# Kernel optimization log

Hardware: AMD Instinct MI355X
Metric: run time of the kernel (lower is better)

## Reference

```python
"""Hybrid streaming-encoder trunk: DEPTH pre-norm residual layers over all SEQ frames.

Even layers: one combined input projection whose columns are split between two
parallel head groups,
  (A) chunked gMLP spatial gating over 128-frame blocks (8 groups), and
  (B) gated depthwise short convolution of width 3 (8 channel groups),
whose outputs are concatenated and mapped by one output projection.
Odd layers: multi-head latent attention (low-rank q / kv latents, decoupled rotary
key shared by all heads) under the block-causal chunk mask.
Every layer then cross-attends (4 heads) into 256 memory tokens and applies a
squared-ReLU MLP. A final RMSNorm closes the trunk.

Inputs : x (BATCH, SEQ, D_MODEL) f32, mem (BATCH, N_MEM, D_MODEL) f32,
         positions (BATCH, SEQ) int32 absolute stream frame indices, plus weights.
Output : (BATCH, SEQ, D_MODEL).
"""
import jax
import jax.numpy as jnp
from jax import lax

D_MODEL = 2048
BATCH = 16
SEQ = 2048
DEPTH = 4

CHUNK = 64
N_MEM = 256
RMS_EPS = 1e-6
MAX_STREAM_CHUNKS = 1024

GMLP_BLOCK = 128
A_WIDTH = D_MODEL // 2
A_GROUPS = 8
A_GROUP_DIM = A_WIDTH // A_GROUPS

B_WIDTH = D_MODEL - A_WIDTH
CONV_WIDTH = 3
AB_IN = 2 * A_WIDTH + 3 * B_WIDTH

C_HEADS = D_MODEL // 128
C_NOPE = 128
C_ROPE = 64
C_V = 128
C_Q_RANK = 512
C_KV_RANK = 256
C_IN = C_Q_RANK + C_KV_RANK + C_ROPE
ROPE_THETA = 10000.0
Q_BLOCK = 128

MEM_HEADS = 4
MEM_HEAD_DIM = D_MODEL // MEM_HEADS

D_FF = 4 * D_MODEL

N_EVEN = (DEPTH + 1) // 2
N_ODD = DEPTH // 2


def rmsnorm(x, g):
    xf = x.astype(jnp.float32)
    y = xf * lax.rsqrt(jnp.mean(xf * xf, axis=-1, keepdims=True) + RMS_EPS)
    return (y * g.astype(jnp.float32)).astype(x.dtype)


def gmlp_spatial_gate(u, v, v_norm_g, w_s, b_s):
    bsz, seq, _ = u.shape
    nb = seq // GMLP_BLOCK
    vg = v.reshape(bsz, seq, A_GROUPS, A_GROUP_DIM)
    vg = rmsnorm(vg, v_norm_g.reshape(A_GROUPS, A_GROUP_DIM))
    vg = vg.reshape(bsz, nb, GMLP_BLOCK, A_GROUPS, A_GROUP_DIM)
    cid = jnp.arange(GMLP_BLOCK) // CHUNK
    mask = (cid[None, :] <= cid[:, None]).astype(w_s.dtype)
    w = w_s * mask[None]
    mixed = jnp.einsum('gij,bnjgc->bnigc', w, vg) + b_s.T[None, None, :, :, None]
    return u * mixed.reshape(bsz, seq, A_WIDTH)


def gated_short_conv(bg, cg, h, conv_w):
    z = cg * h
    seq = z.shape[1]
    zp = jnp.pad(z, ((0, 0), (CONV_WIDTH - 1, 0), (0, 0)))
    conv = sum(conv_w[k] * zp[:, k:k + seq] for k in range(CONV_WIDTH))
    return bg * conv


def mixer_gmlp_conv(xn, w_in, v_norm_g, w_s, b_s, conv_w, w_out):
    z = xn @ w_in
    u, v, bg, cg, h = jnp.split(
        z, [A_WIDTH, 2 * A_WIDTH, 2 * A_WIDTH + B_WIDTH, 2 * A_WIDTH + 2 * B_WIDTH], axis=-1)
    y_a = gmlp_spatial_gate(jax.nn.gelu(u), jax.nn.gelu(v), v_norm_g, w_s, b_s)
    y_b = gated_short_conv(bg, cg, h, conv_w)
    return jnp.concatenate([y_a, y_b], axis=-1) @ w_out


def rope_tables(positions):
    inv = ROPE_THETA ** (-jnp.arange(0, C_ROPE, 2, dtype=jnp.float32) / C_ROPE)
    ang = positions.astype(jnp.float32)[..., None] * inv
    return jnp.cos(ang), jnp.sin(ang)


def apply_rope(x, cos, sin):
    half = x.shape[-1] // 2
    x1 = x[..., :half].astype(jnp.float32)
    x2 = x[..., half:].astype(jnp.float32)
    return jnp.concatenate([x1 * cos - x2 * sin, x2 * cos + x1 * sin], axis=-1).astype(x.dtype)


def mixer_mla(xn, positions, w_in, q_norm_g, kv_norm_g, w_uq, w_ukv, w_out):
    bsz, seq, _ = xn.shape
    z = xn @ w_in
    c_q, c_kv, k_rope = jnp.split(z, [C_Q_RANK, C_Q_RANK + C_KV_RANK], axis=-1)
    q = (rmsnorm(c_q, q_norm_g) @ w_uq).reshape(bsz, seq, C_HEADS, C_NOPE + C_ROPE)
    kv = (rmsnorm(c_kv, kv_norm_g) @ w_ukv).reshape(bsz, seq, C_HEADS, C_NOPE + C_V)
    cos, sin = rope_tables(positions)
    q_nope = q[..., :C_NOPE]
    q_rope = apply_rope(q[..., C_NOPE:], cos[:, :, None], sin[:, :, None])
    k_nope = kv[..., :C_NOPE]
    v = kv[..., C_NOPE:]
    k_rope = apply_rope(k_rope, cos, sin)
    scale = (C_NOPE + C_ROPE) ** -0.5
    chunk_id = jnp.arange(seq) // CHUNK
    outs = []
    for qb in range(seq // Q_BLOCK):
        q0, q1 = qb * Q_BLOCK, (qb + 1) * Q_BLOCK
        s = (jnp.einsum('bqhd,bkhd->bhqk', q_nope[:, q0:q1], k_nope[:, :q1])
             + jnp.einsum('bqhr,bkr->bhqk', q_rope[:, q0:q1], k_rope[:, :q1]))
        s = s.astype(jnp.float32) * scale
        mask = chunk_id[None, :q1] <= chunk_id[q0:q1, None]
        s = jnp.where(mask[None, None], s, -jnp.inf)
        p = jax.nn.softmax(s, axis=-1).astype(v.dtype)
        outs.append(jnp.einsum('bhqk,bkhd->bqhd', p, v[:, :q1]))
    o = jnp.concatenate(outs, axis=1).reshape(bsz, seq, C_HEADS * C_V)
    return o @ w_out


def mem_cross_attention(xn, memn, wq, wk, wv, wo):
    bsz, seq, _ = xn.shape
    n_mem = memn.shape[1]
    q = (xn @ wq).reshape(bsz, seq, MEM_HEADS, MEM_HEAD_DIM)
    k = (memn @ wk).reshape(bsz, n_mem, MEM_HEADS, MEM_HEAD_DIM)
    v = (memn @ wv).reshape(bsz, n_mem, MEM_HEADS, MEM_HEAD_DIM)
    s = jnp.einsum('bqhd,bmhd->bhqm', q, k).astype(jnp.float32) * (MEM_HEAD_DIM ** -0.5)
    p = jax.nn.softmax(s, axis=-1).astype(v.dtype)
    o = jnp.einsum('bhqm,bmhd->bqhd', p, v).reshape(bsz, seq, D_MODEL)
    return o @ wo


def squared_relu_mlp(xn, w1, w2):
    h = jax.nn.relu(xn @ w1)
    return (h * h) @ w2


def _normal(key, shape, scale):
    return jax.random.normal(key, shape, jnp.float32) * scale


def _gain(key, shape):
    return 1.0 + 0.02 * jax.random.normal(key, shape, jnp.float32)


def setup_inputs(seed: int = 0) -> dict:
    key = jax.random.key(seed)
    ks = jax.random.split(key, 26)
    d = D_MODEL
    offset = jax.random.randint(ks[2], (BATCH, 1), 0, MAX_STREAM_CHUNKS, dtype=jnp.int32) * CHUNK
    positions = offset + jnp.arange(SEQ, dtype=jnp.int32)[None, :]
    return {
        'x': _normal(ks[0], (BATCH, SEQ, d), 1.0),
        'mem': _normal(ks[1], (BATCH, N_MEM, d), 1.0),
        'positions': positions,
        'norm_mix_g': _gain(ks[3], (DEPTH, d)),
        'norm_mem_q_g': _gain(ks[4], (DEPTH, d)),
        'norm_mem_kv_g': _gain(ks[5], (DEPTH, d)),
        'norm_ffn_g': _gain(ks[6], (DEPTH, d)),
        'final_norm_g': _gain(ks[7], (d,)),
        'ab_w_in': _normal(ks[8], (N_EVEN, d, AB_IN), d ** -0.5),
        'a_v_norm_g': _gain(ks[9], (N_EVEN, A_WIDTH)),
        'a_w_s': _normal(ks[10], (N_EVEN, A_GROUPS, GMLP_BLOCK, GMLP_BLOCK), GMLP_BLOCK ** -0.5),
        'a_b_s': _gain(ks[11], (N_EVEN, A_GROUPS, GMLP_BLOCK)),
        'b_conv_w': _normal(ks[12], (N_EVEN, CONV_WIDTH, B_WIDTH), CONV_WIDTH ** -0.5),
        'ab_w_out': _normal(ks[13], (N_EVEN, A_WIDTH + B_WIDTH, d), (A_WIDTH + B_WIDTH) ** -0.5),
        'c_w_in': _normal(ks[14], (N_ODD, d, C_IN), d ** -0.5),
        'c_q_norm_g': _gain(ks[15], (N_ODD, C_Q_RANK)),
        'c_kv_norm_g': _gain(ks[16], (N_ODD, C_KV_RANK)),
        'c_w_uq': _normal(ks[17], (N_ODD, C_Q_RANK, C_HEADS * (C_NOPE + C_ROPE)), C_Q_RANK ** -0.5),
        'c_w_ukv': _normal(ks[18], (N_ODD, C_KV_RANK, C_HEADS * (C_NOPE + C_V)), C_KV_RANK ** -0.5),
        'c_w_out': _normal(ks[19], (N_ODD, C_HEADS * C_V, d), (C_HEADS * C_V) ** -0.5),
        'm_wq': _normal(ks[20], (DEPTH, d, d), d ** -0.5),
        'm_wk': _normal(ks[21], (DEPTH, d, d), d ** -0.5),
        'm_wv': _normal(ks[22], (DEPTH, d, d), d ** -0.5),
        'm_wo': _normal(ks[23], (DEPTH, d, d), d ** -0.5),
        'f_w1': _normal(ks[24], (DEPTH, d, D_FF), d ** -0.5),
        'f_w2': _normal(ks[25], (DEPTH, D_FF, d), D_FF ** -0.5),
    }


def reference(x, mem, positions, norm_mix_g, norm_mem_q_g, norm_mem_kv_g, norm_ffn_g,
              final_norm_g, ab_w_in, a_v_norm_g, a_w_s, a_b_s, b_conv_w, ab_w_out,
              c_w_in, c_q_norm_g, c_kv_norm_g, c_w_uq, c_w_ukv, c_w_out,
              m_wq, m_wk, m_wv, m_wo, f_w1, f_w2):
    for layer in range(DEPTH):
        xn = rmsnorm(x, norm_mix_g[layer])
        if layer % 2 == 0:
            e = layer // 2
            x = x + mixer_gmlp_conv(xn, ab_w_in[e], a_v_norm_g[e], a_w_s[e], a_b_s[e],
                                    b_conv_w[e], ab_w_out[e])
        else:
            o = layer // 2
            x = x + mixer_mla(xn, positions, c_w_in[o], c_q_norm_g[o], c_kv_norm_g[o],
                              c_w_uq[o], c_w_ukv[o], c_w_out[o])
        x = x + mem_cross_attention(rmsnorm(x, norm_mem_q_g[layer]),
                                    rmsnorm(mem, norm_mem_kv_g[layer]),
                                    m_wq[layer], m_wk[layer], m_wv[layer], m_wo[layer])
        x = x + squared_relu_mlp(rmsnorm(x, norm_ffn_g[layer]), f_w1[layer], f_w2[layer])
    return rmsnorm(x, final_norm_g)
```

## Files before the change

### kernel.hip

```cpp
#include <hip/hip_runtime.h>
#include <cstdio>
#include <cstdint>
#include <cmath>

#ifndef PHM
#define PHM 0xFFFFF
#endif
#ifndef MK_PER_PHASE
#define MK_PER_PHASE 0
#endif

namespace pg8 {
#define PG8_LAS __attribute__((address_space(3)))
typedef unsigned short bf16_t;
typedef short bf16x8 __attribute__((ext_vector_type(8)));
typedef float f32x4 __attribute__((ext_vector_type(4)));
typedef unsigned u32x4 __attribute__((ext_vector_type(4)));
constexpr int BM = 256, BK = 64, HALF = 128, HTB = HALF * BK * 2, STAGE_BYTES = 8 * HTB, NXCD = 8, WGM = 8;

__host__ __device__ __forceinline__ int lds_byte(int r, int c) { const int st = (r >> 4) * 2 + (c >> 5), rr = r & 15, cc = c & 31, ob = rr * 64 + cc * 2; return st * 1024 + (ob ^ (((ob >> 9) & 1) << 5)); }
__host__ __device__ __forceinline__ void stage_rc(int b, int& R, int& C) { const int st = b / 1024, sb = b % 1024, swz = sb ^ (((sb >> 9) & 1) << 5); R = (st >> 1) * 16 + swz / 64; C = (st & 1) * 32 + (swz % 64) / 2; }
__host__ __device__ __forceinline__ int perm32(int rho) { const int n = rho >> 4, i = rho & 15; return 8 * (i >> 2) + 4 * n + (i & 3); }

struct Unit { int pm, pn, z0, z1; };
struct Gemm { const bf16_t* A; const bf16_t* Bt; int lda, ldb, K, nM, nN, nZ0, nZ1; long aZ0, aZ1, bZ0, bZ1; };

struct Order {
    int nN, nwg, G, c, lgM, lgZ0, mN;
    __device__ __forceinline__ void init(const Gemm& g, int G_, int c_) { nN = g.nN; nwg = g.nM * g.nZ0 * g.nZ1 * g.nN; G = G_; c = c_;
        lgM = 31 - __builtin_clz(g.nM); lgZ0 = 31 - __builtin_clz(g.nZ0); mN = ((1 << 20) + g.nN - 1) / g.nN; }
    __device__ __forceinline__ bool next(int i, Unit& u) const {
        const int L = i * G + c; if (L >= nwg) return false;
        const int wgid = (L & 7) * (nwg >> 3) + (L >> 3);
        const int w8 = wgid >> 3, gid = (int)(((unsigned)w8 * (unsigned)mN) >> 20);
        const int gm = gid * 8 + (wgid & 7); u.pn = w8 - gid * nN;
        u.pm = gm & ((1 << lgM) - 1); const int z = gm >> lgM; u.z0 = z & ((1 << lgZ0) - 1); u.z1 = z >> lgZ0; return true;
    }
};

__device__ __forceinline__ unsigned cvt_pk_bf16(float lo, float hi) { unsigned r; asm volatile("v_cvt_pk_bf16_f32 %0, %1, %2" : "=v"(r) : "v"(lo), "v"(hi)); return r; }

enum { EP_BF16 = 0, EP_RELU2 = 1, EP_RESID = 2, EP_F32S = 3 };
template <int MODE> struct Epi {
    static constexpr bool PERM = (MODE == EP_BF16 || MODE == EP_RELU2);
    void* out; const float* src; int ldc, rM, rZ0, rZ1, cZ0, cZ1; float scale;
    __device__ __forceinline__ void operator()(const f32x4 (&acc)[2][2][4][2], const Unit& u, int wr, int wc, int fr, int fq) const {
        const int row0 = u.pm * rM + u.z0 * rZ0 + u.z1 * rZ1 + wr * 64 + fr;
        const int colb = u.pn * BM + u.z0 * cZ0 + u.z1 * cZ1 + wc * 32;
        if constexpr (PERM) {
            bf16_t* O = (bf16_t*)out; const int col0 = colb + 8 * fq;
#pragma unroll
            for (int ai = 0; ai < 2; ++ai)
#pragma unroll
                for (int m = 0; m < 4; ++m) { bf16_t* rowp = O + (size_t)(row0 + ai * HALF + m * 16) * ldc + col0;
#pragma unroll
                    for (int bj = 0; bj < 2; ++bj) { f32x4 v0 = acc[ai][bj][m][0], v1 = acc[ai][bj][m][1];
                        if constexpr (MODE == EP_RELU2) {
#pragma unroll
                            for (int j = 0; j < 4; ++j) { const float a = fmaxf(v0[j], 0.f), b = fmaxf(v1[j], 0.f); v0[j] = a * a; v1[j] = b * b; } }
                        u32x4 w; w.x = cvt_pk_bf16(v0[0], v0[1]); w.y = cvt_pk_bf16(v0[2], v0[3]); w.z = cvt_pk_bf16(v1[0], v1[1]); w.w = cvt_pk_bf16(v1[2], v1[3]);
                        *(u32x4*)(rowp + bj * HALF) = w; } }
        } else {
            float* C = (float*)out; const int col0 = colb + 4 * fq;
#pragma unroll
            for (int ai = 0; ai < 2; ++ai)
#pragma unroll
                for (int m = 0; m < 4; ++m) { const size_t off = (size_t)(row0 + ai * HALF + m * 16) * ldc + col0;
#pragma unroll
                    for (int bj = 0; bj < 2; ++bj)
#pragma unroll
                        for (int n = 0; n < 2; ++n) {
                            if constexpr (MODE == EP_RESID) { const f32x4 bs = *(const f32x4*)(src + off + bj * HALF + n * 16); *(f32x4*)(C + off + bj * HALF + n * 16) = bs + acc[ai][bj][m][n]; }
                            else { *(f32x4*)(C + off + bj * HALF + n * 16) = acc[ai][bj][m][n] * scale; } }
                    if constexpr (MODE == EP_RESID) asm volatile("" ::: "memory"); }
        }
    }
};

template <class EpiT, bool ALIGN_EPI>
__device__ __forceinline__ void gemm_phase(PG8_LAS unsigned char* lds, const Gemm g, const Order& S, const EpiT& E) {
    int tid = threadIdx.x; asm volatile("" : "+v"(tid));
    const int wid = __builtin_amdgcn_readfirstlane(tid >> 6), lane = tid & 63, wr = wid >> 2, wc = wid & 3, fr = lane & 15, fq = lane >> 4;
    const int K = g.K, nt = K / BK;
    unsigned voffA[2], voffB[2];
#pragma unroll
    for (int i = 0; i < 2; ++i) { int R, C; stage_rc(tid * 16 + i * 8192, R, C); const int Rb = EpiT::PERM ? ((R & ~31) + perm32(R & 31)) : R;
        voffA[i] = (unsigned)(R * g.lda + C) * 2u; voffB[i] = (unsigned)(Rb * g.ldb + C) * 2u; }
    const size_t kstep = (size_t)(BK * 2);
    const size_t hstepA = (size_t)HALF * g.lda * 2, hstepB = (size_t)HALF * g.ldb * 2;
    const unsigned ldsw = (unsigned)wid * 1024u;
    const int aoff = lds_byte(wr * 64 + fr, fq * 8), boff = lds_byte(wc * 32 + fr, fq * 8);
#define PG8_SA(b, h) (((b) * 2 + (h)) * HTB)
#define PG8_SB(b, h) ((4 + (b) * 2 + (h)) * HTB)
#define PG8_STAGE(bufoff, gbase, voff) do { _Pragma("unroll") for (int _i = 0; _i < 2; ++_i) \
        __builtin_amdgcn_global_load_lds((const unsigned*)((const char*)(gbase) + (voff)[_i]), (PG8_LAS unsigned*)(lds + (bufoff) + ldsw + _i * 8192), 16, 0, 0); } while (0)
#define PG8_LDA(dst, b, h) do { _Pragma("unroll") for (int m = 0; m < 4; ++m) _Pragma("unroll") for (int k = 0; k < 2; ++k) dst[m][k] = *(const PG8_LAS bf16x8*)(lds + PG8_SA(b, h) + aoff + m * 2048 + k * 1024); } while (0)
#define PG8_LDB(dst, b, h) do { _Pragma("unroll") for (int n = 0; n < 2; ++n) _Pragma("unroll") for (int k = 0; k < 2; ++k) dst[n][k] = *(const PG8_LAS bf16x8*)(lds + PG8_SB(b, h) + boff + n * 2048 + k * 1024); } while (0)
#define PG8_MMA(ai, bj, At, Bt) do { __builtin_amdgcn_s_setprio(1); _Pragma("unroll") for (int m = 0; m < 4; ++m) _Pragma("unroll") for (int n = 0; n < 2; ++n) _Pragma("unroll") for (int k = 0; k < 2; ++k) \
        acc[ai][bj][m][n] = __builtin_amdgcn_mfma_f32_16x16x32_bf16(Bt[n][k], At[m][k], acc[ai][bj][m][n], 0, 0, 0); __builtin_amdgcn_s_setprio(0); } while (0)
#define PG8_WAIT_V(n) asm volatile("s_waitcnt vmcnt(" #n ")" ::: "memory")
#define PG8_WAIT_L(n) asm volatile("s_waitcnt lgkmcnt(" #n ")" ::: "memory")
#define PG8_BAR __builtin_amdgcn_s_barrier()
#define PG8_SCHED __builtin_amdgcn_sched_barrier(0)
#define PG8_TILEA(u) ((const char*)(g.A + (u).z0 * g.aZ0 + (u).z1 * g.aZ1 + (long)(u).pm * BM * g.lda))
#define PG8_TILEB(u) ((const char*)(g.Bt + (u).z0 * g.bZ0 + (u).z1 * g.bZ1 + (long)(u).pn * BM * g.ldb))
    Unit cur, nxt; int ui = 0;
    if (!S.next(0, cur)) return;
    f32x4 acc[2][2][4][2];
#pragma unroll
    for (int a = 0; a < 2; ++a)
#pragma unroll
        for (int b = 0; b < 2; ++b)
#pragma unroll
            for (int m = 0; m < 4; ++m)
#pragma unroll
                for (int n = 0; n < 2; ++n) acc[a][b][m][n] = (f32x4){0.f, 0.f, 0.f, 0.f};
    bf16x8 At[4][2], B0[2][2], B1[2][2];
    const char* cA = PG8_TILEA(cur); const char* cB = PG8_TILEB(cur);
    PG8_STAGE(PG8_SB(0, 0), cB, voffB); PG8_STAGE(PG8_SB(0, 1), cB + hstepB, voffB); PG8_STAGE(PG8_SA(0, 0), cA, voffA); PG8_STAGE(PG8_SA(0, 1), cA + hstepA, voffA);
    if (wr == 1) PG8_BAR;
    PG8_WAIT_V(2); PG8_BAR;
    PG8_STAGE(PG8_SB(1, 0), cB + kstep, voffB); PG8_STAGE(PG8_SA(1, 0), cA + kstep, voffA); PG8_STAGE(PG8_SB(1, 1), cB + hstepB + kstep, voffB);
    PG8_WAIT_V(6); PG8_BAR;
    for (;;) {
        const bool has_next = S.next(ui + 1, nxt);
        const char* nA = has_next ? PG8_TILEA(nxt) : cA; const char* nB = has_next ? PG8_TILEB(nxt) : cB;
        for (int t = 0; t < nt; t += 2) {
            const bool last = (t == nt - 2);
            const char* a1 = cA + (size_t)(t + 1) * kstep;
            const char* a2 = last ? nA : cA + (size_t)(t + 2) * kstep; const char* b2 = last ? nB : cB + (size_t)(t + 2) * kstep;
            const char* a3 = a2 + kstep; const char* b3 = b2 + kstep;
            PG8_LDB(B0, 0, 0); PG8_LDB(B1, 0, 1); PG8_SCHED; PG8_LDA(At, 0, 0); PG8_STAGE(PG8_SA(1, 1), a1 + hstepA, voffA);
            PG8_WAIT_V(8); PG8_WAIT_L(0); PG8_BAR; PG8_MMA(0, 0, At, B0); PG8_MMA(0, 1, At, B1); PG8_BAR; PG8_SCHED;
            PG8_LDA(At, 0, 1); PG8_STAGE(PG8_SB(0, 0), b2, voffB); PG8_STAGE(PG8_SB(0, 1), b2 + hstepB, voffB); PG8_STAGE(PG8_SA(0, 0), a2, voffA);
            PG8_WAIT_V(8); PG8_WAIT_L(0); PG8_BAR; PG8_MMA(1, 0, At, B0); PG8_MMA(1, 1, At, B1); PG8_BAR; PG8_SCHED;
            PG8_LDB(B0, 1, 0); PG8_LDB(B1, 1, 1); PG8_SCHED; PG8_LDA(At, 1, 0); PG8_STAGE(PG8_SA(0, 1), a2 + hstepA, voffA);
            PG8_WAIT_V(8); PG8_WAIT_L(0); PG8_BAR; PG8_MMA(0, 0, At, B0); PG8_MMA(0, 1, At, B1); PG8_BAR; PG8_SCHED;
            PG8_LDA(At, 1, 1); PG8_STAGE(PG8_SB(1, 0), b3, voffB); PG8_STAGE(PG8_SB(1, 1), b3 + hstepB, voffB); PG8_STAGE(PG8_SA(1, 0), a3, voffA);
            PG8_WAIT_V(8); PG8_WAIT_L(0); PG8_BAR; PG8_MMA(1, 0, At, B0); PG8_MMA(1, 1, At, B1); PG8_BAR; PG8_SCHED;
        }
        if constexpr (ALIGN_EPI) { if (wr == 0) PG8_BAR; }
        E(acc, cur, wr, wc, fr, fq);
        if (!has_next) break;
#pragma unroll
        for (int a = 0; a < 2; ++a)
#pragma unroll
            for (int b = 0; b < 2; ++b)
#pragma unroll
                for (int m = 0; m < 4; ++m)
#pragma unroll
                    for (int n = 0; n < 2; ++n) acc[a][b][m][n] = (f32x4){0.f, 0.f, 0.f, 0.f};
        cur = nxt; cA = nA; cB = nB; ++ui;
        if constexpr (ALIGN_EPI) { if (wr == 1) PG8_BAR; }
    }
    PG8_WAIT_V(0);
    if constexpr (!ALIGN_EPI) { if (wr == 0) PG8_BAR; }
    PG8_BAR;
#undef PG8_SA
#undef PG8_SB
#undef PG8_STAGE
#undef PG8_LDA
#undef PG8_LDB
#undef PG8_MMA
#undef PG8_WAIT_V
#undef PG8_WAIT_L
#undef PG8_BAR
#undef PG8_SCHED
#undef PG8_TILEA
#undef PG8_TILEB
}
}

constexpr int NWAVES = 8;
constexpr int BATCH = 16, SEQ = 2048, D = 2048, M = BATCH * SEQ, NMEM = 256, MMEM = BATCH * NMEM, DEPTH = 4;
constexpr int AB_IN = 5120, C_IN = 832, C_INP = 1024, DFF = 8192;
constexpr float RMS_EPS = 1e-6f;

constexpr size_t MiB = 1u << 20;
constexpr size_t WS_CTL = 0, CTL_ZERO_BYTES = 1 * MiB;
constexpr size_t WS_ROPE = 8 * MiB;
constexpr size_t WS_W = 16 * MiB;
constexpr size_t W_MIXA = 0, W_UQ = 4 * MiB, W_UK = 8 * MiB, W_UV = 9 * MiB, W_MIXB = 20 * MiB, W_WQ = 28 * MiB, W_WKV = 36 * MiB, W_WO = 52 * MiB, W_W1 = 60 * MiB, W_W2 = 92 * MiB;
constexpr size_t WS_XN = 144 * MiB;
constexpr size_t WS_BIG = 272 * MiB;
constexpr size_t B_Q = 0, B_KN = 192 * MiB, B_VT = 320 * MiB, B_CQN = 448 * MiB, B_CKVN = 480 * MiB, B_KR = 496 * MiB;
constexpr size_t B_S = 0, B_P = 128 * MiB;
constexpr size_t WS_WQKT = 784 * MiB, WS_VWOT = 848 * MiB, WS_KVM = 912 * MiB, WS_MEMN = 944 * MiB, WS_WSM = 960 * MiB, WS_END = 961 * MiB;
constexpr int CW_TMO = 0, CW_BAR = 4096;

constexpr int RING_OFF = 0, RING_BYTES = 131072;
constexpr int LDSCTL_OFF = RING_BYTES, MISC_OFF = LDSCTL_OFF + 320;
constexpr int LDS_BYTES = 147456;
constexpr int PTAB_OFF = LDSCTL_OFF + 512;
constexpr int INVF_OFF = LDSCTL_OFF + 1024;

#define LAS __attribute__((address_space(3)))
typedef unsigned short bf16;
typedef unsigned v4u __attribute__((ext_vector_type(4)));
typedef unsigned v2u __attribute__((ext_vector_type(2)));
typedef float f32x4 __attribute__((ext_vector_type(4)));
typedef short bf16x8 __attribute__((ext_vector_type(8)));
typedef short s16x4 __attribute__((ext_vector_type(4)));
#define LDS_WAIT() asm volatile("s_waitcnt lgkmcnt(0)" ::: "memory")

__device__ __forceinline__ float bf2f(unsigned short b) { return __uint_as_float(((unsigned)b) << 16); }
__device__ __forceinline__ float bflo(unsigned w) { return __uint_as_float(w << 16); }
__device__ __forceinline__ float bfhi(unsigned w) { return __uint_as_float(w & 0xffff0000u); }
__device__ __forceinline__ unsigned pk2(float lo, float hi) { return pg8::cvt_pk_bf16(lo, hi); }
__device__ __forceinline__ float gelu_tanh(float x) {
    const float y = 0.7978845608028654f * (x + 0.044715f * x * x * x);
    return x / (1.0f + __expf(-2.0f * y));
}

#define XB_TMO      128
#define XB_XCNT(j)  (256  + 64 * (j))
#define XB_XSUB(j)  (1280 + 64 * (j))
#define XB_XGEN(j)  (2304 + 64 * (j))
#define XB_TOP      3328
#define XB_TOPGEN   3392
#define XCD_BAR_WORDS 3456
#define XB_SPIN_CAP (1u << 18)
__device__ __forceinline__ unsigned xb_ld(unsigned* p)              { return __hip_atomic_load(p, __ATOMIC_RELAXED, __HIP_MEMORY_SCOPE_AGENT); }
__device__ __forceinline__ unsigned xb_add(unsigned* p, unsigned v) { return __hip_atomic_fetch_add(p, v, __ATOMIC_RELAXED, __HIP_MEMORY_SCOPE_AGENT); }
__device__ __forceinline__ unsigned xb_xcc_id() { return (unsigned)__builtin_amdgcn_s_getreg((3 << 11) | 20) & 0xFu; }
#define XB_SPIN(cond, bar) do { unsigned _sp = 0; while (cond) { __builtin_amdgcn_s_sleep(1); \
    if ((++_sp & 255u) == 0u) { if (xb_ld(&(bar)[XB_TMO])) break; if (_sp > XB_SPIN_CAP) { atomicAdd(&(bar)[XB_TMO], 1u); break; } } } } while (0)
struct XcdBarrier { unsigned* bar; unsigned x; volatile LAS unsigned* st; };
__device__ __forceinline__ XcdBarrier xcd_barrier_post(unsigned* bar, volatile LAS unsigned* st) {
    XcdBarrier b; b.bar = bar; b.x = xb_xcc_id(); b.st = st;
    if (threadIdx.x == 0) (void)xb_add(&bar[XB_XCNT(b.x)], 1u);
    return b;
}
__device__ __forceinline__ void xcd_barrier_complete(unsigned* bar, unsigned x, unsigned& nloc, unsigned& nx) {
    const unsigned G = gridDim.x * gridDim.y * gridDim.z;
    unsigned sum, cnt, mine, sp = 0u;
    for (;;) {
        sum = 0u; cnt = 0u; mine = 0u;
#pragma unroll
        for (unsigned j = 0; j < 16; ++j) { const unsigned c = xb_ld(&bar[XB_XCNT(j)]); sum += c; cnt += (c > 0u) ? 1u : 0u; mine = (j == x) ? c : mine; }
        if (sum == G) break;
        __builtin_amdgcn_s_sleep(1);
        if ((++sp & 255u) == 0u) { if (xb_ld(&bar[XB_TMO])) break; if (sp > XB_SPIN_CAP) { atomicAdd(&bar[XB_TMO], 1u); break; } }
    }
    nloc = mine > 0u ? mine : 1u; nx = cnt > 0u ? cnt : 1u;
}
__device__ __forceinline__ void xcd_barrier(const XcdBarrier& b) {
    asm volatile("s_waitcnt vmcnt(0)" ::: "memory");
    __syncthreads();
    if (threadIdx.x == 0) {
        unsigned* bar = b.bar;
        __builtin_amdgcn_s_waitcnt(0);
        unsigned nloc = b.st[0], nx = b.st[1];
        if (nloc == 0u) { xcd_barrier_complete(bar, b.x, nloc, nx); b.st[0] = nloc; b.st[1] = nx; }
        const unsigned old = xb_add(&bar[XB_XSUB(b.x)], 1u);
        const unsigned gen = old / nloc;
        if (old + 1u == (gen + 1u) * nloc) {
            __builtin_amdgcn_fence(__ATOMIC_RELEASE, "agent");
            asm volatile("s_waitcnt vmcnt(0)" ::: "memory");
            const unsigned og = xb_add(&bar[XB_TOP], 1u);
            const unsigned tg = og / nx;
            if (og + 1u == (tg + 1u) * nx) xb_add(&bar[XB_TOPGEN], 1u);
            else XB_SPIN(xb_ld(&bar[XB_TOPGEN]) == tg, bar);
            __builtin_amdgcn_fence(__ATOMIC_ACQUIRE, "agent");
            xb_add(&bar[XB_XGEN(b.x)], 1u);
            asm volatile("s_waitcnt vmcnt(0)" ::: "memory");
        } else {
            XB_SPIN(xb_ld(&bar[XB_XGEN(b.x)]) == gen, bar);
            __builtin_amdgcn_fence(__ATOMIC_ACQUIRE, "agent");
            asm volatile("s_waitcnt vmcnt(0)" ::: "memory");
        }
    }
    __syncthreads();
}

__device__ __forceinline__ float wave_sum(float v) {
#pragma unroll
    for (int o = 1; o < 64; o <<= 1) v += __shfl_xor(v, o);
    return v;
}
__device__ __forceinline__ float wave_max(float v) {
#pragma unroll
    for (int o = 1; o < 64; o <<= 1) v = fmaxf(v, __shfl_xor(v, o));
    return v;
}

__device__ __forceinline__ unsigned char* ldptr(LAS unsigned char* lds, int k) {
    const volatile LAS unsigned* p = (const volatile LAS unsigned*)(lds + PTAB_OFF) + 2 * k;
    const unsigned lo = __builtin_amdgcn_readfirstlane(p[0]), hi = __builtin_amdgcn_readfirstlane(p[1]);
    return (unsigned char*)(__attribute__((address_space(1))) unsigned char*)(((unsigned long long)hi << 32) | (unsigned long long)lo);
}
template <int MODE>
__device__ __forceinline__ void transpose_item(const float* W, int K, int N, bf16* WT, bf16* WT2, int row_off, LAS float* scr, int item, int lane) {
    const int nblk = N / 32, kb = item / nblk, nb = item % nblk, k0 = 64 * kb, n0 = 32 * nb;
#pragma unroll 8
    for (int i = 0; i < 32; ++i) { const int kk = 2 * i + (lane >> 5); scr[kk * 33 + (lane & 31)] = W[(size_t)(k0 + kk) * N + n0 + (lane & 31)]; }
    LDS_WAIT(); asm volatile("" ::: "memory");
    bf16* dst = WT; int r0 = row_off + n0;
    if (MODE == 1) { const int h = n0 >> 8, w = n0 & 255; if (w < 128) { dst = WT; r0 = h * 128 + w; } else { dst = WT2; r0 = h * 128 + w - 128; } }
    const int c = lane & 7;
#pragma unroll
    for (int j = 0; j < 4; ++j) { const int n = (lane >> 3) + 8 * j; const LAS float* s = scr + (8 * c) * 33 + n;
        v4u o; o.x = pk2(s[0 * 33], s[1 * 33]); o.y = pk2(s[2 * 33], s[3 * 33]); o.z = pk2(s[4 * 33], s[5 * 33]); o.w = pk2(s[6 * 33], s[7 * 33]);
        *(v4u*)(dst + (size_t)(r0 + n) * K + k0 + 8 * c) = o; }
    LDS_WAIT(); asm volatile("" ::: "memory");
}

__device__ __forceinline__ void norm_rows_bf16(const float* X, const float* gain, bf16* out, int nrows, int gw, int NGW, int lane) {
    for (int m = gw; m < nrows; m += NGW) {
        const f32x4* xr = (const f32x4*)(X + (size_t)m * D) + lane;
        f32x4 v[8]; float s = 0.f;
#pragma unroll
        for (int j = 0; j < 8; ++j) { v[j] = xr[64 * j]; s += (v[j].x * v[j].x + v[j].y * v[j].y) + (v[j].z * v[j].z + v[j].w * v[j].w); }
        const float r = 1.0f / sqrtf(wave_sum(s) * (1.0f / D) + RMS_EPS);
        v2u* o8 = (v2u*)(out + (size_t)m * D) + lane;
#pragma unroll
        for (int j = 0; j < 8; ++j) { const f32x4 gv = ((const f32x4*)gain)[lane + 64 * j]; v2u w; w.x = pk2(v[j].x * r * gv.x, v[j].y * r * gv.y); w.y = pk2(v[j].z * r * gv.z, v[j].w * r * gv.w); o8[64 * j] = w; }
    }
}

namespace att {
constexpr int KT_BYTES = 64 * 384, VROW = 144, VT_BYTES = 128 * VROW, BUF = KT_BYTES + VT_BYTES;
struct T { const bf16* Q; const bf16* KN; const bf16* KR; const bf16* VT; bf16* O; const float* rope; };
constexpr float QK_SCALE = 0.07216878364870322f;
constexpr float C2 = QK_SCALE * 1.4426950408889634f;

__device__ __forceinline__ void unit(LAS unsigned char* lds, const T& t, int b, int h, int u, int tid, int wave, int lane) {
    const int r = lane & 15, g = lane >> 4;
    const int q0 = 256 * u + 32 * wave, cq = q0 >> 6, ntiles = 4 * u + 4;
    const size_t rowb = (size_t)b * SEQ;
    bf16x8 qf[2][6];
#pragma unroll
    for (int qs = 0; qs < 2; ++qs) {
        const bf16* qp = t.Q + (rowb + q0 + 16 * qs + r) * 3072 + h * 192 + 8 * g;
#pragma unroll
        for (int s = 0; s < 6; ++s) qf[qs][s] = *(const bf16x8*)(qp + 32 * s);
        const float* rp = t.rope + (rowb + q0 + 16 * qs + r) * 64 + 8 * g;
        const f32x4 c0 = *(const f32x4*)rp, c1 = *(const f32x4*)(rp + 4), s0 = *(const f32x4*)(rp + 32), s1 = *(const f32x4*)(rp + 36);
        const float cs[8] = {c0.x, c0.y, c0.z, c0.w, c1.x, c1.y, c1.z, c1.w}, sn[8] = {s0.x, s0.y, s0.z, s0.w, s1.x, s1.y, s1.z, s1.w};
        bf16x8 x1 = qf[qs][4], x2 = qf[qs][5]; float o1[8], o2[8];
#pragma unroll
        for (int e = 0; e < 8; ++e) { const float a = bf2f((unsigned short)x1[e]), bb = bf2f((unsigned short)x2[e]); o1[e] = a * cs[e] - bb * sn[e]; o2[e] = bb * cs[e] + a * sn[e]; }
        v4u w1, w2; w1.x = pk2(o1[0], o1[1]); w1.y = pk2(o1[2], o1[3]); w1.z = pk2(o1[4], o1[5]); w1.w = pk2(o1[6], o1[7]);
        w2.x = pk2(o2[0], o2[1]); w2.y = pk2(o2[2], o2[3]); w2.z = pk2(o2[4], o2[5]); w2.w = pk2(o2[6], o2[7]);
        qf[qs][4] = __builtin_bit_cast(bf16x8, w1); qf[qs][5] = __builtin_bit_cast(bf16x8, w2);
    }
    v4u kreg[3], vreg[2];
#define ATT_LOAD(jt) do { int t2 = tid; asm volatile("" : "+v"(t2)); \
        _Pragma("unroll") for (int i = 0; i < 3; ++i) { const int ch = t2 + 512 * i, key = ch / 24, c16 = ch % 24; const size_t krow = rowb + (size_t)(jt) * 64 + key; \
            const bf16* sp = (c16 < 16) ? t.KN + krow * 2048 + h * 128 + c16 * 8 : t.KR + krow * 64 + (c16 - 16) * 8; kreg[i] = *(const v4u*)sp; } \
        _Pragma("unroll") for (int i = 0; i < 2; ++i) { const int ch = t2 + 512 * i, dv = ch >> 3, c16 = ch & 7; \
            vreg[i] = *(const v4u*)(t.VT + ((size_t)b * 2048 + h * 128 + dv) * 2048 + (jt) * 64 + c16 * 8); } } while (0)
#define ATT_STORE(bo) do { int t2 = tid; asm volatile("" : "+v"(t2)); \
        _Pragma("unroll") for (int i = 0; i < 3; ++i) { const int ch = t2 + 512 * i, key = ch / 24, c16 = ch % 24; *(LAS v4u*)(lds + (bo) + key * 384 + ((c16 ^ (key & 7)) << 4)) = kreg[i]; } \
        _Pragma("unroll") for (int i = 0; i < 2; ++i) { const int ch = t2 + 512 * i, dv = ch >> 3, c16 = ch & 7; *(LAS v4u*)(lds + (bo) + KT_BYTES + dv * VROW + c16 * 16) = vreg[i]; } } while (0)
    float mrow[2] = {-1e30f, -1e30f}, lsum[2] = {0.f, 0.f};
    f32x4 oacc[8][2];
#pragma unroll
    for (int tt = 0; tt < 8; ++tt) { oacc[tt][0] = (f32x4){0.f, 0.f, 0.f, 0.f}; oacc[tt][1] = (f32x4){0.f, 0.f, 0.f, 0.f}; }
    const int offE = (g ^ (r & 7)) << 4, offO = offE ^ 64;
    const int kbase = r * 384, vbase = KT_BYTES + r * VROW + 8 * g;

    ATT_LOAD(0); ATT_STORE(0);
    __syncthreads();
    for (int jt = 0; jt < ntiles; ++jt) {
        const int bo = (jt & 1) * BUF, bn = ((jt + 1) & 1) * BUF;
        const bool more = (jt + 1 < ntiles);
        if (more) ATT_LOAD(jt + 1);
        if (jt <= cq) {
            f32x4 sc[4][2];
#pragma unroll
            for (int kt = 0; kt < 4; ++kt) { sc[kt][0] = (f32x4){0.f, 0.f, 0.f, 0.f}; sc[kt][1] = (f32x4){0.f, 0.f, 0.f, 0.f}; }
#pragma unroll
            for (int kt = 0; kt < 4; ++kt)
#pragma unroll
                for (int s = 0; s < 6; ++s) {
                    const bf16x8 kf = *(const LAS bf16x8*)(lds + bo + kbase + kt * (16 * 384) + (s >> 1) * 128 + ((s & 1) ? offO : offE));
                    sc[kt][0] = __builtin_amdgcn_mfma_f32_16x16x32_bf16(kf, qf[0][s], sc[kt][0], 0, 0, 0);
                    sc[kt][1] = __builtin_amdgcn_mfma_f32_16x16x32_bf16(kf, qf[1][s], sc[kt][1], 0, 0, 0);
                }
            bf16x8 pf[2][2];
#pragma unroll
            for (int qs = 0; qs < 2; ++qs) {
                float mx = sc[0][qs][0];
#pragma unroll
                for (int kt = 0; kt < 4; ++kt)
#pragma unroll
                    for (int j = 0; j < 4; ++j) mx = fmaxf(mx, sc[kt][qs][j]);
                mx = fmaxf(mx, __shfl_xor(mx, 16)); mx = fmaxf(mx, __shfl_xor(mx, 32));
                const float mnew = fmaxf(mrow[qs], mx), alpha = __builtin_amdgcn_exp2f((mrow[qs] - mnew) * C2), mc = mnew * C2;
                mrow[qs] = mnew;
                float ps = 0.f; float p[4][4];
#pragma unroll
                for (int kt = 0; kt < 4; ++kt)
#pragma unroll
                    for (int j = 0; j < 4; ++j) { p[kt][j] = __builtin_amdgcn_exp2f(sc[kt][qs][j] * C2 - mc); ps += p[kt][j]; }
                lsum[qs] = lsum[qs] * alpha + ps;
#pragma unroll
                for (int s2 = 0; s2 < 2; ++s2) { v4u w; w.x = pk2(p[2 * s2][0], p[2 * s2][1]); w.y = pk2(p[2 * s2][2], p[2 * s2][3]); w.z = pk2(p[2 * s2 + 1][0], p[2 * s2 + 1][1]); w.w = pk2(p[2 * s2 + 1][2], p[2 * s2 + 1][3]);
                    pf[qs][s2] = __builtin_bit_cast(bf16x8, w); }
#pragma unroll
                for (int tt = 0; tt < 8; ++tt) oacc[tt][qs] = oacc[tt][qs] * alpha;
            }
#pragma unroll
            for (int tt = 0; tt < 8; ++tt)
#pragma unroll
                for (int s2 = 0; s2 < 2; ++s2) {
                    const v2u lo = *(const LAS v2u*)(lds + bo + vbase + tt * (16 * VROW) + s2 * 64);
                    const v2u hi = *(const LAS v2u*)(lds + bo + vbase + tt * (16 * VROW) + s2 * 64 + 32);
                    const v4u vv = {lo.x, lo.y, hi.x, hi.y}; const bf16x8 vf = __builtin_bit_cast(bf16x8, vv);
                    oacc[tt][0] = __builtin_amdgcn_mfma_f32_16x16x32_bf16(vf, pf[0][s2], oacc[tt][0], 0, 0, 0);
                    oacc[tt][1] = __builtin_amdgcn_mfma_f32_16x16x32_bf16(vf, pf[1][s2], oacc[tt][1], 0, 0, 0);
                }
        }
        if (more) ATT_STORE(bn);
        __syncthreads();
    }
#undef ATT_LOAD
#undef ATT_STORE
#pragma unroll
    for (int qs = 0; qs < 2; ++qs) {
        float l = lsum[qs]; l += __shfl_xor(l, 16); l += __shfl_xor(l, 32);
        const float inv = 1.0f / l;
        bf16* op = t.O + (rowb + q0 + 16 * qs + r) * 2048 + h * 128 + 4 * g;
#pragma unroll
        for (int tt = 0; tt < 8; ++tt) { const f32x4 o = oacc[tt][qs] * inv; v2u w; w.x = pk2(o.x, o.y); w.y = pk2(o.z, o.w); *(v2u*)(op + 16 * tt) = w; }
    }
}
}

struct Args {
    const float* in[26]; float* out; unsigned char* ws; int ph_lo, ph_hi; float inv_freq[32];
};
constexpr int PH_PER_LAYER = 16, PH_FINAL = DEPTH * PH_PER_LAYER, PH_TOTAL = PH_FINAL + 1;

__global__ void __launch_bounds__(NWAVES * 64, 2) trunk_fwd(Args args) {
    extern __shared__ __attribute__((aligned(16))) unsigned char lds_raw[];
    LAS unsigned char* lds = (LAS unsigned char*)lds_raw;
    volatile LAS unsigned* MISC = (volatile LAS unsigned*)(lds + MISC_OFF);
    const int wave = __builtin_amdgcn_readfirstlane((int)threadIdx.x >> 6);
    const int G = gridDim.x, cid = blockIdx.x;
    const int gw = cid * NWAVES + wave, NGW = G * NWAVES, GT = G * NWAVES * 64;
    for (int u = threadIdx.x; u < (LDS_BYTES - LDSCTL_OFF) / 4; u += NWAVES * 64) ((LAS unsigned*)(lds + LDSCTL_OFF))[u] = 0u;
    __syncthreads();
    if (threadIdx.x == 0) {
        LAS unsigned long long* pt = (LAS unsigned long long*)(lds + PTAB_OFF);
#pragma unroll
        for (int k = 0; k < 26; ++k) pt[k] = (unsigned long long)args.in[k];
        pt[26] = (unsigned long long)args.out; pt[27] = (unsigned long long)args.ws;
        LAS float* fv = (LAS float*)(lds + INVF_OFF);
#pragma unroll
        for (int k = 0; k < 32; ++k) fv[k] = args.inv_freq[k];
    }
    __syncthreads();
#if MK_PER_PHASE
#define GRID_BAR() do { } while (0)
#else
    (void)xcd_barrier_post((unsigned*)(args.ws + WS_CTL) + CW_BAR, MISC + 8);
#define GRID_BAR() do { XcdBarrier b_; b_.bar = (unsigned*)(ldptr(lds, 27) + WS_CTL) + CW_BAR; unsigned x_ = xb_xcc_id(); asm volatile("" : "+s"(x_)); b_.x = x_; b_.st = MISC + 8; xcd_barrier(b_); } while (0)
#endif
    const int lo = args.ph_lo, hi = args.ph_hi;
#define IN(k) (lo <= (k) && (k) < hi)
#define BOTH(k) (IN(k) && IN((k) + 1))
#define SEAM(k) do { if (BOTH(k)) GRID_BAR(); } while (0)
#define INP(k) ((const float*)ldptr(lds, (k)))
#define PHASE_IDS() int tid = threadIdx.x; asm volatile("" : "+v"(tid)); const int lane = tid & 63, gtid = cid * (NWAVES * 64) + tid; (void)lane; (void)gtid
#define PHASE_PTRS() PHASE_IDS(); unsigned char* ws = ldptr(lds, 27); float* X = (float*)ldptr(lds, 26); unsigned char* W = ws + WS_W; bf16* XN = (bf16*)(ws + WS_XN); unsigned char* BIG = ws + WS_BIG; (void)X; (void)W; (void)XN; (void)BIG

    for (int layer = 0; layer < DEPTH; ++layer) {
        const int pb = layer * PH_PER_LAYER;
        const bool odd = (layer & 1) != 0; const int eo = layer >> 1;

        if (((PHM >> 0) & 1) && IN(pb + 0)) {
            PHASE_PTRS();
            LAS float* scr = (LAS float*)(lds + RING_OFF + wave * 16384);
            bf16* W_mixa = (bf16*)(W + W_MIXA); bf16* W_mixb = (bf16*)(W + W_MIXB); bf16* W_wkv = (bf16*)(W + W_WKV);
            int it = gw;
#define TR_JOB(MODE, Wsrc, KK, NN, DST, DST2, ROWOFF) { const int n_items = ((KK) / 64) * ((NN) / 32); for (; it < n_items; it += NGW) transpose_item<MODE>((Wsrc), (KK), (NN), (DST), (DST2), (ROWOFF), scr, it, lane); it -= n_items; }
            if (!odd) {
                TR_JOB(0, INP(8) + (size_t)eo * D * AB_IN, D, AB_IN, W_mixa, W_mixa, 0);
                TR_JOB(0, INP(13) + (size_t)eo * D * D, D, D, W_mixb, W_mixb, 0);
            } else {
                TR_JOB(0, INP(14) + (size_t)eo * D * C_IN, D, C_IN, W_mixa, W_mixa, 0);
                TR_JOB(0, INP(17) + (size_t)eo * 512 * 3072, 512, 3072, (bf16*)(W + W_UQ), (bf16*)(W + W_UQ), 0);
                TR_JOB(1, INP(18) + (size_t)eo * 256 * 4096, 256, 4096, (bf16*)(W + W_UK), (bf16*)(W + W_UV), 0);
                TR_JOB(0, INP(19) + (size_t)eo * D * D, D, D, W_mixb, W_mixb, 0);
            }
            TR_JOB(0, INP(21) + (size_t)layer * D * D, D, D, W_wkv, W_wkv, 0);
            TR_JOB(0, INP(22) + (size_t)layer * D * D, D, D, W_wkv, W_wkv, D);
            TR_JOB(0, INP(23) + (size_t)layer * D * D, D, D, (bf16*)(W + W_WO), (bf16*)(W + W_WO), 0);
            TR_JOB(0, INP(24) + (size_t)layer * D * DFF, D, DFF, (bf16*)(W + W_W1), (bf16*)(W + W_W1), 0);
            TR_JOB(0, INP(25) + (size_t)layer * DFF * D, DFF, D, (bf16*)(W + W_W2), (bf16*)(W + W_W2), 0);
#undef TR_JOB
            {
                const float* wq = INP(20) + (size_t)layer * D * D; v4u* dst = (v4u*)(W + W_WQ);
                for (int i = gtid; i < D * D / 8; i += GT) { const f32x4 a = ((const f32x4*)wq)[2 * i], b = ((const f32x4*)wq)[2 * i + 1];
                    v4u o; o.x = pk2(a.x, a.y); o.y = pk2(a.z, a.w); o.z = pk2(b.x, b.y); o.w = pk2(b.z, b.w); dst[i] = o; }
            }
            if (!odd) {
                const float* wsp = INP(10) + (size_t)eo * 8 * 128 * 128; bf16* WSM = (bf16*)(ws + WS_WSM);
                for (int i = gtid; i < 8 * 128 * 128; i += GT) { const int ii = (i >> 7) & 127, jj = i & 127; const float v = ((jj >> 6) <= (ii >> 6)) ? wsp[i] : 0.f; WSM[i] = (bf16)(pk2(v, 0.f) & 0xffffu); }
            }
            if (layer == 0) {
                const int* positions = (const int*)INP(2); float* ROPE = (float*)(ws + WS_ROPE); const LAS float* fv = (const LAS float*)(lds + INVF_OFF);
                for (int i = gtid; i < M * 32; i += GT) { const int row = i >> 5, fi = i & 31;
                    const float ang = (float)positions[row] * fv[fi];
                    const double rev = (double)ang * 0.15915494309189535; const float fr = (float)(rev - floor(rev));
                    ROPE[(size_t)row * 64 + fi] = __builtin_amdgcn_cosf(fr); ROPE[(size_t)row * 64 + 32 + fi] = __builtin_amdgcn_sinf(fr); }
            }
            norm_rows_bf16(INP(1), INP(5) + (size_t)layer * D, (bf16*)(ws + WS_MEMN), MMEM, gw, NGW, lane);
            norm_rows_bf16((layer == 0) ? INP(0) : (const float*)X, INP(3) + (size_t)layer * D, XN, M, gw, NGW, lane);
            __syncthreads();
        }
        SEAM(pb + 0);

        if (((PHM >> 1) & 1) && IN(pb + 1)) {
            {
                PHASE_PTRS();
                pg8::Gemm g{XN, (const bf16*)(W + W_MIXA), D, D, D, M / 256, odd ? C_INP / 256 : AB_IN / 256, 1, 1, 0, 0, 0, 0};
                pg8::Order S; S.init(g, G, cid);
                pg8::Epi<pg8::EP_BF16> E{(void*)BIG, nullptr, odd ? C_INP : AB_IN, 256, 0, 0, 0, 0, 1.f};
                pg8::gemm_phase<pg8::Epi<pg8::EP_BF16>, true>(lds + RING_OFF, g, S, E);
            }
            {
                PHASE_PTRS();
                pg8::Gemm g{(const bf16*)(ws + WS_MEMN), (const bf16*)(W + W_WKV), D, D, D, MMEM / 256, 2 * D / 256, 1, 1, 0, 0, 0, 0};
                pg8::Order S; S.init(g, G, cid);
                pg8::Epi<pg8::EP_BF16> E{(void*)(ws + WS_KVM), nullptr, 2 * D, 256, 0, 0, 0, 0, 1.f};
                pg8::gemm_phase<pg8::Epi<pg8::EP_BF16>, true>(lds + RING_OFF, g, S, E);
            }
        }
        SEAM(pb + 1);

        if (((PHM >> 2) & 1) && IN(pb + 2)) {
            if (!odd) {
                PHASE_PTRS();
                const bf16* Z = (const bf16*)BIG; const bf16* WSM = (const bf16*)(ws + WS_WSM);
                const float* vng = INP(9) + (size_t)eo * 1024; const float* bsp = INP(11) + (size_t)eo * 1024; const float* cw = INP(12) + (size_t)eo * 3 * 1024;
                for (int uidx = cid; uidx < 2048; uidx += G) {
                    const int nb = uidx >> 3, gq = uidx & 7; const size_t row0 = (size_t)nb * 128;
                    {
                        const int j = tid >> 2, qd = tid & 3;
                        const v4u* vp = (const v4u*)(Z + (row0 + j) * AB_IN + 1024 + gq * 128 + qd * 32);
                        float vals[32]; float ss = 0.f;
#pragma unroll
                        for (int k4 = 0; k4 < 4; ++k4) { const v4u w = vp[k4]; const unsigned ww[4] = {w.x, w.y, w.z, w.w};
#pragma unroll
                            for (int e = 0; e < 4; ++e) { const float a = gelu_tanh(bflo(ww[e])), b = gelu_tanh(bfhi(ww[e])); vals[k4 * 8 + 2 * e] = a; vals[k4 * 8 + 2 * e + 1] = b; ss += a * a + b * b; } }
                        ss += __shfl_xor(ss, 1); ss += __shfl_xor(ss, 2);
                        const float rinv = 1.0f / sqrtf(ss * (1.0f / 128.0f) + RMS_EPS);
                        const float* gp = vng + gq * 128 + qd * 32;
                        LAS bf16* vt = (LAS bf16*)(lds + RING_OFF);
#pragma unroll
                        for (int k = 0; k < 32; ++k) vt[(qd * 32 + k) * 136 + j] = (bf16)(pk2(vals[k] * rinv * gp[k], 0.f) & 0xffffu);
                    }
                    __syncthreads();
                    {
                        const int r = lane & 15, g4 = lane >> 4; const int irow = 16 * wave + r;
                        bf16x8 wf[4];
#pragma unroll
                        for (int s = 0; s < 4; ++s) wf[s] = *(const bf16x8*)(WSM + ((size_t)(gq * 128 + irow) * 128 + 32 * s + 8 * g4));
                        const float bs = bsp[gq * 128 + irow];
                        const bf16* up = Z + (row0 + irow) * AB_IN + gq * 128 + 4 * g4;
                        bf16* yp = XN + (row0 + irow) * D + gq * 128 + 4 * g4;
#pragma unroll
                        for (int t = 0; t < 8; ++t) {
                            f32x4 acc = (f32x4){0.f, 0.f, 0.f, 0.f};
#pragma unroll
                            for (int s = 0; s < 4; ++s) { const bf16x8 vf = *(const LAS bf16x8*)(lds + RING_OFF + (16 * t + r) * 272 + (32 * s + 8 * g4) * 2);
                                acc = __builtin_amdgcn_mfma_f32_16x16x32_bf16(vf, wf[s], acc, 0, 0, 0); }
                            const v2u uw = *(const v2u*)(up + 16 * t);
                            const float u0 = gelu_tanh(bflo(uw.x)), u1 = gelu_tanh(bfhi(uw.x)), u2 = gelu_tanh(bflo(uw.y)), u3 = gelu_tanh(bfhi(uw.y));
                            v2u o; o.x = pk2(u0 * (acc.x + bs), u1 * (acc.y + bs)); o.y = pk2(u2 * (acc.z + bs), u3 * (acc.w + bs));
                            *(v2u*)(yp + 16 * t) = o;
                        }
                    }
                    __syncthreads();
                }
                for (int i = gtid; i < M * 128; i += GT) {
                    const int row = i >> 7, c8 = (i & 127) * 8, tpos = row & (SEQ - 1);
                    const bf16* zr = Z + (size_t)row * AB_IN;
                    const v4u bg = *(const v4u*)(zr + 2048 + c8);
                    float zc[3][8];
#pragma unroll
                    for (int k = 0; k < 3; ++k) {
                        if (tpos - k >= 0) { const v4u cg = *(const v4u*)(zr - (size_t)k * AB_IN + 3072 + c8), hh = *(const v4u*)(zr - (size_t)k * AB_IN + 4096 + c8);
                            const unsigned cgw[4] = {cg.x, cg.y, cg.z, cg.w}, hw[4] = {hh.x, hh.y, hh.z, hh.w};
#pragma unroll
                            for (int e = 0; e < 4; ++e) { zc[k][2 * e] = bflo(cgw[e]) * bflo(hw[e]); zc[k][2 * e + 1] = bfhi(cgw[e]) * bfhi(hw[e]); } }
                        else {
#pragma unroll
                            for (int e = 0; e < 8; ++e) zc[k][e] = 0.f; }
                    }
                    const unsigned bgw[4] = {bg.x, bg.y, bg.z, bg.w}; float y[8];
#pragma unroll
                    for (int e = 0; e < 8; ++e) { const float bgv = (e & 1) ? bfhi(bgw[e >> 1]) : bflo(bgw[e >> 1]);
                        const float conv = cw[c8 + e] * zc[2][e] + cw[1024 + c8 + e] * zc[1][e] + cw[2048 + c8 + e] * zc[0][e]; y[e] = bgv * conv; }
                    v4u o; o.x = pk2(y[0], y[1]); o.y = pk2(y[2], y[3]); o.z = pk2(y[4], y[5]); o.w = pk2(y[6], y[7]);
                    *(v4u*)(XN + (size_t)row * D + 1024 + c8) = o;
                }
            } else {
                PHASE_PTRS();
                const bf16* LAT = (const bf16*)BIG; bf16* CQN = (bf16*)(BIG + B_CQN); bf16* CKVN = (bf16*)(BIG + B_CKVN); bf16* KR = (bf16*)(BIG + B_KR);
                const float* ROPE = (const float*)(ws + WS_ROPE);
                const float* gqn = INP(15) + (size_t)eo * 512; const float* gkv = INP(16) + (size_t)eo * 256;
                for (int m = gw; m < M; m += NGW) {
                    const bf16* lp = LAT + (size_t)m * C_INP;
                    {
                        const v4u w = *(const v4u*)(lp + 8 * lane); const unsigned ww[4] = {w.x, w.y, w.z, w.w}; float f[8]; float ss = 0.f;
#pragma unroll
                        for (int e = 0; e < 4; ++e) { f[2 * e] = bflo(ww[e]); f[2 * e + 1] = bfhi(ww[e]); ss += f[2 * e] * f[2 * e] + f[2 * e + 1] * f[2 * e + 1]; }
                        const float rr = 1.0f / sqrtf(wave_sum(ss) * (1.0f / 512.0f) + RMS_EPS); const float* gp = gqn + 8 * lane;
                        v4u o; o.x = pk2(f[0] * rr * gp[0], f[1] * rr * gp[1]); o.y = pk2(f[2] * rr * gp[2], f[3] * rr * gp[3]); o.z = pk2(f[4] * rr * gp[4], f[5] * rr * gp[5]); o.w = pk2(f[6] * rr * gp[6], f[7] * rr * gp[7]);
                        *(v4u*)(CQN + (size_t)m * 512 + 8 * lane) = o;
                    }
                    {
                        const int l2 = lane & 31; const v4u w = *(const v4u*)(lp + 512 + 8 * l2); const unsigned ww[4] = {w.x, w.y, w.z, w.w}; float f[8]; float ss = 0.f;
#pragma unroll
                        for (int e = 0; e < 4; ++e) { f[2 * e] = bflo(ww[e]); f[2 * e + 1] = bfhi(ww[e]); ss += f[2 * e] * f[2 * e] + f[2 * e + 1] * f[2 * e + 1]; }
                        if (lane >= 32) ss = 0.f;
                        const float rr = 1.0f / sqrtf(wave_sum(ss) * (1.0f / 256.0f) + RMS_EPS); const float* gp = gkv + 8 * l2;
                        v4u o; o.x = pk2(f[0] * rr * gp[0], f[1] * rr * gp[1]); o.y = pk2(f[2] * rr * gp[2], f[3] * rr * gp[3]); o.z = pk2(f[4] * rr * gp[4], f[5] * rr * gp[5]); o.w = pk2(f[6] * rr * gp[6], f[7] * rr * gp[7]);
                        if (lane < 32) *(v4u*)(CKVN + (size_t)m * 256 + 8 * l2) = o;
                    }
                    if (lane < 4) {
                        const v4u w1 = *(const v4u*)(lp + 768 + 8 * lane), w2 = *(const v4u*)(lp + 800 + 8 * lane);
                        const unsigned a1[4] = {w1.x, w1.y, w1.z, w1.w}, a2[4] = {w2.x, w2.y, w2.z, w2.w};
                        const float* rp = ROPE + (size_t)m * 64 + 8 * lane; float o1[8], o2[8];
#pragma unroll
                        for (int e = 0; e < 8; ++e) { const float xa = (e & 1) ? bfhi(a1[e >> 1]) : bflo(a1[e >> 1]), xb = (e & 1) ? bfhi(a2[e >> 1]) : bflo(a2[e >> 1]);
                            const float cc = rp[e], sn = rp[32 + e]; o1[e] = xa * cc - xb * sn; o2[e] = xb * cc + xa * sn; }
                        v4u q1, q2; q1.x = pk2(o1[0], o1[1]); q1.y = pk2(o1[2], o1[3]); q1.z = pk2(o1[4], o1[5]); q1.w = pk2(o1[6], o1[7]);
                        q2.x = pk2(o2[0], o2[1]); q2.y = pk2(o2[2], o2[3]); q2.z = pk2(o2[4], o2[5]); q2.w = pk2(o2[6], o2[7]);
                        *(v4u*)(KR + (size_t)m * 64 + 8 * lane) = q1; *(v4u*)(KR + (size_t)m * 64 + 32 + 8 * lane) = q2;
                    }
                }
            }
            __syncthreads();
            {
                PHASE_PTRS();
                pg8::Gemm g{(const bf16*)(ws + WS_KVM), (const bf16*)(W + W_WQ), 2 * D, D, 512, MMEM / 256, D / 256, 4, 1, 512, 0, 512, 0};
                pg8::Order S; S.init(g, G, cid);
                pg8::Epi<pg8::EP_BF16> E{(void*)(ws + WS_WQKT), nullptr, D, 1024, 256, 0, 0, 0, 1.f};
                pg8::gemm_phase<pg8::Epi<pg8::EP_BF16>, true>(lds + RING_OFF, g, S, E);
            }
            {
                PHASE_PTRS();
                pg8::Gemm g{(const bf16*)(W + W_WO), (const bf16*)(ws + WS_KVM) + D, D, 2 * D, 512, D / 256, 1, 4, BATCH, 512, 0, 512, (long)256 * 2 * D};
                pg8::Order S; S.init(g, G, cid);
                pg8::Epi<pg8::EP_BF16> E{(void*)(ws + WS_VWOT), nullptr, 1024, 256, 0, 2048, 256, 0, 1.f};
                pg8::gemm_phase<pg8::Epi<pg8::EP_BF16>, true>(lds + RING_OFF, g, S, E);
            }
        }
        SEAM(pb + 2);

        if (((PHM >> 3) & 1) && odd && IN(pb + 3)) {
            {
                PHASE_PTRS();
                pg8::Gemm g{(const bf16*)(BIG + B_CQN), (const bf16*)(W + W_UQ), 512, 512, 512, M / 256, 3072 / 256, 1, 1, 0, 0, 0, 0};
                pg8::Order S; S.init(g, G, cid);
                pg8::Epi<pg8::EP_BF16> E{(void*)(BIG + B_Q), nullptr, 3072, 256, 0, 0, 0, 0, 1.f};
                pg8::gemm_phase<pg8::Epi<pg8::EP_BF16>, true>(lds + RING_OFF, g, S, E);
            }
            {
                PHASE_PTRS();
                pg8::Gemm g{(const bf16*)(BIG + B_CKVN), (const bf16*)(W + W_UK), 256, 256, 256, M / 256, 2048 / 256, 1, 1, 0, 0, 0, 0};
                pg8::Order S; S.init(g, G, cid);
                pg8::Epi<pg8::EP_BF16> E{(void*)(BIG + B_KN), nullptr, 2048, 256, 0, 0, 0, 0, 1.f};
                pg8::gemm_phase<pg8::Epi<pg8::EP_BF16>, true>(lds + RING_OFF, g, S, E);
            }
            {
                PHASE_PTRS();
                pg8::Gemm g{(const bf16*)(W + W_UV), (const bf16*)(BIG + B_CKVN), 256, 256, 256, 2048 / 256, SEQ / 256, 1, BATCH, 0, 0, 0, (long)SEQ * 256};
                pg8::Order S; S.init(g, G, cid);
                pg8::Epi<pg8::EP_BF16> E{(void*)(BIG + B_VT), nullptr, 2048, 256, 0, 2048, 0, 0, 1.f};
                pg8::gemm_phase<pg8::Epi<pg8::EP_BF16>, true>(lds + RING_OFF, g, S, E);
            }
        }
        if (odd) SEAM(pb + 3);

        if (((PHM >> 5) & 1) && odd && IN(pb + 5)) {
            PHASE_PTRS();
            const att::T t{(const bf16*)(BIG + B_Q), (const bf16*)(BIG + B_KN), (const bf16*)(BIG + B_KR), (const bf16*)(BIG + B_VT), XN, (const float*)(ws + WS_ROPE)};
            for (int idx = cid; idx < 1024; idx += G) {
                const int bh = idx >> 2, p = idx & 3, b = bh >> 4, h = bh & 15;
                att::unit(lds + RING_OFF, t, b, h, p, tid, wave, lane);
                att::unit(lds + RING_OFF, t, b, h, 7 - p, tid, wave, lane);
            }
        }
        if (odd) SEAM(pb + 5);

        if (((PHM >> 6) & 1) && IN(pb + 6)) {
            PHASE_PTRS();
            pg8::Gemm g{XN, (const bf16*)(W + W_MIXB), D, D, D, M / 256, D / 256, 1, 1, 0, 0, 0, 0};
            pg8::Order S; S.init(g, G, cid);
            pg8::Epi<pg8::EP_RESID> E{(void*)X, (layer == 0) ? INP(0) : (const float*)X, D, 256, 0, 0, 0, 0, 1.f};
            pg8::gemm_phase<pg8::Epi<pg8::EP_RESID>, true>(lds + RING_OFF, g, S, E);
        }
        SEAM(pb + 6);

        if (((PHM >> 7) & 1) && IN(pb + 7)) { PHASE_PTRS(); norm_rows_bf16(X, INP(4) + (size_t)layer * D, XN, M, gw, NGW, lane); }
        SEAM(pb + 7);

        if (((PHM >> 8) & 1) && IN(pb + 8)) {
            PHASE_PTRS();
            pg8::Gemm g{XN, (const bf16*)(ws + WS_WQKT), D, D, D, SEQ / 256, 1024 / 256, 1, BATCH, 0, (long)SEQ * D, 0, (long)1024 * D};
            pg8::Order S; S.init(g, G, cid);
            pg8::Epi<pg8::EP_F32S> E{(void*)(BIG + B_S), nullptr, 1024, 256, 0, SEQ, 0, 0, 0.04419417382415922f};
            pg8::gemm_phase<pg8::Epi<pg8::EP_F32S>, true>(lds + RING_OFF, g, S, E);
        }
        SEAM(pb + 8);

        if (((PHM >> 9) & 1) && IN(pb + 9)) {
            PHASE_PTRS();
            const float* Sm = (const float*)(BIG + B_S); bf16* P = (bf16*)(BIG + B_P);
            for (int m = gw; m < M; m += NGW) {
#pragma unroll
                for (int hh = 0; hh < 4; ++hh) {
                    const f32x4 v = *(const f32x4*)(Sm + (size_t)m * 1024 + hh * 256 + 4 * lane);
                    const float mx = wave_max(fmaxf(fmaxf(v.x, v.y), fmaxf(v.z, v.w)));
                    const float e0 = __expf(v.x - mx), e1 = __expf(v.y - mx), e2 = __expf(v.z - mx), e3 = __expf(v.w - mx);
                    const float inv = 1.0f / wave_sum((e0 + e1) + (e2 + e3));
                    v2u o; o.x = pk2(e0 * inv, e1 * inv); o.y = pk2(e2 * inv, e3 * inv);
                    *(v2u*)(P + (size_t)m * 1024 + hh * 256 + 4 * lane) = o;
                }
            }
        }
        SEAM(pb + 9);

        if (((PHM >> 10) & 1) && IN(pb + 10)) {
            PHASE_PTRS();
            pg8::Gemm g{(const bf16*)(BIG + B_P), (const bf16*)(ws + WS_VWOT), 1024, 1024, 1024, SEQ / 256, D / 256, 1, BATCH, 0, (long)SEQ * 1024, 0, (long)D * 1024};
            pg8::Order S; S.init(g, G, cid);
            pg8::Epi<pg8::EP_RESID> E{(void*)X, X, D, 256, 0, SEQ, 0, 0, 1.f};
            pg8::gemm_phase<pg8::Epi<pg8::EP_RESID>, true>(lds + RING_OFF, g, S, E);
        }
        SEAM(pb + 10);

        if (((PHM >> 11) & 1) && IN(pb + 11)) { PHASE_PTRS(); norm_rows_bf16(X, INP(6) + (size_t)layer * D, XN, M, gw, NGW, lane); }
        SEAM(pb + 11);

        if (((PHM >> 12) & 1) && IN(pb + 12)) {
            PHASE_PTRS();
            pg8::Gemm g{XN, (const bf16*)(W + W_W1), D, D, D, M / 256, DFF / 256, 1, 1, 0, 0, 0, 0};
            pg8::Order S; S.init(g, G, cid);
            pg8::Epi<pg8::EP_RELU2> E{(void*)BIG, nullptr, DFF, 256, 0, 0, 0, 0, 1.f};
            pg8::gemm_phase<pg8::Epi<pg8::EP_RELU2>, true>(lds + RING_OFF, g, S, E);
        }
        SEAM(pb + 12);

        if (((PHM >> 13) & 1) && IN(pb + 13)) {
            PHASE_PTRS();
            pg8::Gemm g{(const bf16*)BIG, (const bf16*)(W + W_W2), DFF, DFF, DFF, M / 256, D / 256, 1, 1, 0, 0, 0, 0};
            pg8::Order S; S.init(g, G, cid);
            pg8::Epi<pg8::EP_RESID> E{(void*)X, X, D, 256, 0, 0, 0, 0, 1.f};
            pg8::gemm_phase<pg8::Epi<pg8::EP_RESID>, true>(lds + RING_OFF, g, S, E);
        }
        if (IN(pb + 13) && IN(pb + PH_PER_LAYER)) GRID_BAR();
    }

    if (((PHM >> 16) & 1) && IN(PH_FINAL)) {
        PHASE_PTRS();
        const float* gain = INP(7);
        for (int m = gw; m < M; m += NGW) {
            f32x4* xr = (f32x4*)(X + (size_t)m * D) + lane;
            f32x4 v[8]; float s = 0.f;
#pragma unroll
            for (int j = 0; j < 8; ++j) { v[j] = xr[64 * j]; s += (v[j].x * v[j].x + v[j].y * v[j].y) + (v[j].z * v[j].z + v[j].w * v[j].w); }
            const float r = 1.0f / sqrtf(wave_sum(s) * (1.0f / D) + RMS_EPS);
#pragma unroll
            for (int j = 0; j < 8; ++j) { const f32x4 gv = ((const f32x4*)gain)[lane + 64 * j]; xr[64 * j] = v[j] * r * gv; }
        }
    }
#undef IN
#undef BOTH
#undef SEAM
}

extern "C" void kernel_launch(void* const* d_in, const int* in_sizes, int n_in, void* d_out, int out_size, void* d_ws, size_t ws_size, hipStream_t stream) {
    static int grid = 0;
    if (grid == 0) {
        if (n_in != 26 || out_size != M * D || ws_size < WS_END) { fprintf(stderr, "kernel_launch: unexpected problem (n_in %d, out %d, ws %zu)\n", n_in, out_size, ws_size); grid = -1; return; }
        int dev = 0, cus = 0, per_cu = 0;
        if (hipGetDevice(&dev) != hipSuccess || hipDeviceGetAttribute(&cus, hipDeviceAttributeMultiprocessorCount, dev) != hipSuccess) { grid = -1; return; }
        if (hipFuncSetAttribute((const void*)trunk_fwd, hipFuncAttributeMaxDynamicSharedMemorySize, LDS_BYTES) != hipSuccess) { fprintf(stderr, "kernel_launch: hipFuncSetAttribute failed\n"); grid = -1; return; }
        if (hipOccupancyMaxActiveBlocksPerMultiprocessor(&per_cu, (const void*)trunk_fwd, NWAVES * 64, LDS_BYTES) != hipSuccess || per_cu < 1) { fprintf(stderr, "kernel_launch: occupancy query says %d\n", per_cu); }
        (void)hipGetLastError();
        grid = cus;
    }
    if (grid < 0) return;
    if (hipMemsetAsync((char*)d_ws + WS_CTL, 0, CTL_ZERO_BYTES, stream) != hipSuccess) return;
    Args a{};
    for (int i = 0; i < 26; ++i) a.in[i] = (const float*)d_in[i];
    a.out = (float*)d_out; a.ws = (unsigned char*)d_ws;
    for (int i = 0; i < 32; ++i) a.inv_freq[i] = (float)pow(10000.0, -(double)(2 * i) / 64.0);
#if MK_PER_PHASE
    for (int p = 0; p < PH_TOTAL; ++p) {
        const int k = p % PH_PER_LAYER, layer = p / PH_PER_LAYER;
        if (p < PH_FINAL) { if (k == 4 || k > 13) continue; if (!(layer & 1) && (k == 3 || k == 5)) continue; }
        a.ph_lo = p; a.ph_hi = p + 1;
        hipLaunchKernelGGL(trunk_fwd, dim3(grid), dim3(NWAVES * 64), LDS_BYTES, stream, a);
    }
#else
    a.ph_lo = 0; a.ph_hi = PH_TOTAL;
    hipLaunchKernelGGL(trunk_fwd, dim3(grid), dim3(NWAVES * 64), LDS_BYTES, stream, a);
#endif
}
```

Baseline: 15.56 ms.

## Fold RMSNorm into GEMM epilogues via bf16 residual stream and partial sum-of-squares

Keeps the residual stream in bf16 instead of f32. Residual-GEMM epilogues now also write per-tile partial sums of squares, and the norm gains are folded into the transposed weights. Consumer GEMMs read the raw bf16 residual and apply the row rsqrt scale in their epilogue, which removes the standalone norm phases and their grid barriers. This cuts memory traffic and synchronisation, at the cost of keeping the residual in bf16 (accuracy risk) and adding a debug DBL repeat knob.

```diff
diff --git a/kernel.hip b/kernel.hip
--- a/kernel.hip
+++ b/kernel.hip
@@ -5,6 +5,9 @@
 
 #ifndef PHM
 #define PHM 0xFFFFF
+#endif
+#ifndef DBL
+#define DBL 0
 #endif
 #ifndef MK_PER_PHASE
 #define MK_PER_PHASE 0
@@ -41,38 +44,71 @@
 __device__ __forceinline__ unsigned cvt_pk_bf16(float lo, float hi) { unsigned r; asm volatile("v_cvt_pk_bf16_f32 %0, %1, %2" : "=v"(r) : "v"(lo), "v"(hi)); return r; }
 
 enum { EP_BF16 = 0, EP_RELU2 = 1, EP_RESID = 2, EP_F32S = 3 };
+__device__ __forceinline__ float bf_lo(unsigned w) { return __uint_as_float(w << 16); }
+__device__ __forceinline__ float bf_hi(unsigned w) { return __uint_as_float(w & 0xffff0000u); }
 template <int MODE> struct Epi {
-    static constexpr bool PERM = (MODE == EP_BF16 || MODE == EP_RELU2);
-    void* out; const float* src; int ldc, rM, rZ0, rZ1, cZ0, cZ1; float scale;
+    static constexpr bool PERM = (MODE != EP_F32S);
+    void* out; float* ss; int ldc, rM, rZ0, rZ1, cZ0, cZ1; float scale;
     __device__ __forceinline__ void operator()(const f32x4 (&acc)[2][2][4][2], const Unit& u, int wr, int wc, int fr, int fq) const {
         const int row0 = u.pm * rM + u.z0 * rZ0 + u.z1 * rZ1 + wr * 64 + fr;
         const int colb = u.pn * BM + u.z0 * cZ0 + u.z1 * cZ1 + wc * 32;
-        if constexpr (PERM) {
+        if constexpr (MODE == EP_RESID) {
             bf16_t* O = (bf16_t*)out; const int col0 = colb + 8 * fq;
+            u32x4 cur[2], nxt[2];
+#pragma unroll
+            for (int bj = 0; bj < 2; ++bj) cur[bj] = *(const u32x4*)(O + (size_t)row0 * ldc + col0 + bj * HALF);
+#pragma unroll
+            for (int gi = 0; gi < 8; ++gi) { const int ai = gi >> 2, m = gi & 3; const int rowg = row0 + ai * HALF + m * 16; bf16_t* rowp = O + (size_t)rowg * ldc + col0;
+                if (gi < 7) { const int a2 = (gi + 1) >> 2, m2 = (gi + 1) & 3; const bf16_t* rp2 = O + (size_t)(row0 + a2 * HALF + m2 * 16) * ldc + col0;
+#pragma unroll
+                    for (int bj = 0; bj < 2; ++bj) nxt[bj] = *(const u32x4*)(rp2 + bj * HALF); }
+                asm volatile("" ::: "memory");
+                float sq = 0.f;
+#pragma unroll
+                for (int bj = 0; bj < 2; ++bj) { const f32x4 v0 = acc[ai][bj][m][0], v1 = acc[ai][bj][m][1]; const u32x4 x = cur[bj];
+                    u32x4 w; w.x = cvt_pk_bf16(bf_lo(x.x) + v0[0] * scale, bf_hi(x.x) + v0[1] * scale); w.y = cvt_pk_bf16(bf_lo(x.y) + v0[2] * scale, bf_hi(x.y) + v0[3] * scale);
+                    w.z = cvt_pk_bf16(bf_lo(x.z) + v1[0] * scale, bf_hi(x.z) + v1[1] * scale); w.w = cvt_pk_bf16(bf_lo(x.w) + v1[2] * scale, bf_hi(x.w) + v1[3] * scale);
+                    *(u32x4*)(rowp + bj * HALF) = w;
+                    sq += (bf_lo(w.x) * bf_lo(w.x) + bf_hi(w.x) * bf_hi(w.x)) + (bf_lo(w.y) * bf_lo(w.y) + bf_hi(w.y) * bf_hi(w.y));
+                    sq += (bf_lo(w.z) * bf_lo(w.z) + bf_hi(w.z) * bf_hi(w.z)) + (bf_lo(w.w) * bf_lo(w.w) + bf_hi(w.w) * bf_hi(w.w)); }
+                sq += __shfl_xor(sq, 16); sq += __shfl_xor(sq, 32);
+                if (fq == 0) ss[(size_t)rowg * 32 + u.pn * 4 + wc] = sq;
+                asm volatile("" ::: "memory");
+#pragma unroll
+                for (int bj = 0; bj < 2; ++bj) cur[bj] = nxt[bj]; }
+        } else {
+            float rs[2][4];
 #pragma unroll
             for (int ai = 0; ai < 2; ++ai)
 #pragma unroll
-                for (int m = 0; m < 4; ++m) { bf16_t* rowp = O + (size_t)(row0 + ai * HALF + m * 16) * ldc + col0;
-#pragma unroll
-                    for (int bj = 0; bj < 2; ++bj) { f32x4 v0 = acc[ai][bj][m][0], v1 = acc[ai][bj][m][1];
-                        if constexpr (MODE == EP_RELU2) {
-#pragma unroll
-                            for (int j = 0; j < 4; ++j) { const float a = fmaxf(v0[j], 0.f), b = fmaxf(v1[j], 0.f); v0[j] = a * a; v1[j] = b * b; } }
-                        u32x4 w; w.x = cvt_pk_bf16(v0[0], v0[1]); w.y = cvt_pk_bf16(v0[2], v0[3]); w.z = cvt_pk_bf16(v1[0], v1[1]); w.w = cvt_pk_bf16(v1[2], v1[3]);
-                        *(u32x4*)(rowp + bj * HALF) = w; } }
-        } else {
-            float* C = (float*)out; const int col0 = colb + 4 * fq;
-#pragma unroll
-            for (int ai = 0; ai < 2; ++ai)
-#pragma unroll
-                for (int m = 0; m < 4; ++m) { const size_t off = (size_t)(row0 + ai * HALF + m * 16) * ldc + col0;
-#pragma unroll
-                    for (int bj = 0; bj < 2; ++bj)
-#pragma unroll
-                        for (int n = 0; n < 2; ++n) {
-                            if constexpr (MODE == EP_RESID) { const f32x4 bs = *(const f32x4*)(src + off + bj * HALF + n * 16); *(f32x4*)(C + off + bj * HALF + n * 16) = bs + acc[ai][bj][m][n]; }
-                            else { *(f32x4*)(C + off + bj * HALF + n * 16) = acc[ai][bj][m][n] * scale; } }
-                    if constexpr (MODE == EP_RESID) asm volatile("" ::: "memory"); }
+                for (int m = 0; m < 4; ++m) { float sv = 2048.0f;
+                    if (ss) { const float* pp = ss + (size_t)(row0 + ai * HALF + m * 16) * 32 + 8 * fq; const f32x4 a = *(const f32x4*)pp, b = *(const f32x4*)(pp + 4);
+                        sv = ((a[0] + a[1]) + (a[2] + a[3])) + ((b[0] + b[1]) + (b[2] + b[3])); sv += __shfl_xor(sv, 16); sv += __shfl_xor(sv, 32); }
+                    rs[ai][m] = ss ? __builtin_amdgcn_rsqf(sv * (1.0f / 2048.0f) + 1e-6f) : 1.0f; }
+            if constexpr (PERM) {
+                bf16_t* O = (bf16_t*)out; const int col0 = colb + 8 * fq;
+#pragma unroll
+                for (int ai = 0; ai < 2; ++ai)
+#pragma unroll
+                    for (int m = 0; m < 4; ++m) { bf16_t* rowp = O + (size_t)(row0 + ai * HALF + m * 16) * ldc + col0;
+#pragma unroll
+                        for (int bj = 0; bj < 2; ++bj) { f32x4 v0 = acc[ai][bj][m][0] * rs[ai][m], v1 = acc[ai][bj][m][1] * rs[ai][m];
+                            if constexpr (MODE == EP_RELU2) {
+#pragma unroll
+                                for (int j = 0; j < 4; ++j) { const float a = fmaxf(v0[j], 0.f), b = fmaxf(v1[j], 0.f); v0[j] = a * a; v1[j] = b * b; } }
+                            u32x4 w; w.x = cvt_pk_bf16(v0[0], v0[1]); w.y = cvt_pk_bf16(v0[2], v0[3]); w.z = cvt_pk_bf16(v1[0], v1[1]); w.w = cvt_pk_bf16(v1[2], v1[3]);
+                            *(u32x4*)(rowp + bj * HALF) = w; } }
+            } else {
+                float* C = (float*)out; const int col0 = colb + 4 * fq;
+#pragma unroll
+                for (int ai = 0; ai < 2; ++ai)
+#pragma unroll
+                    for (int m = 0; m < 4; ++m) { const size_t off = (size_t)(row0 + ai * HALF + m * 16) * ldc + col0; const float sc = rs[ai][m] * scale;
+#pragma unroll
+                        for (int bj = 0; bj < 2; ++bj)
+#pragma unroll
+                            for (int n = 0; n < 2; ++n) *(f32x4*)(C + off + bj * HALF + n * 16) = acc[ai][bj][m][n] * sc; }
+            }
         }
     }
 };
@@ -178,6 +214,7 @@
 
 constexpr size_t MiB = 1u << 20;
 constexpr size_t WS_CTL = 0, CTL_ZERO_BYTES = 1 * MiB;
+
 constexpr size_t WS_ROPE = 8 * MiB;
 constexpr size_t WS_W = 16 * MiB;
 constexpr size_t W_MIXA = 0, W_UQ = 4 * MiB, W_UK = 8 * MiB, W_UV = 9 * MiB, W_MIXB = 20 * MiB, W_WQ = 28 * MiB, W_WKV = 36 * MiB, W_WO = 52 * MiB, W_W1 = 60 * MiB, W_W2 = 92 * MiB;
@@ -185,7 +222,8 @@
 constexpr size_t WS_BIG = 272 * MiB;
 constexpr size_t B_Q = 0, B_KN = 192 * MiB, B_VT = 320 * MiB, B_CQN = 448 * MiB, B_CKVN = 480 * MiB, B_KR = 496 * MiB;
 constexpr size_t B_S = 0, B_P = 128 * MiB;
-constexpr size_t WS_WQKT = 784 * MiB, WS_VWOT = 848 * MiB, WS_KVM = 912 * MiB, WS_MEMN = 944 * MiB, WS_WSM = 960 * MiB, WS_END = 961 * MiB;
+constexpr size_t WS_WQKT = 784 * MiB, WS_VWOT = 848 * MiB, WS_KVM = 912 * MiB, WS_MEMN = 944 * MiB, WS_WSM = 960 * MiB, WS_XB = 961 * MiB, WS_SSP = 1089 * MiB, WS_END = 1101 * MiB;
+constexpr size_t SSP_SLOT = (size_t)M * 32;
 constexpr int CW_TMO = 0, CW_BAR = 4096;
 
 constexpr int RING_OFF = 0, RING_BYTES = 131072;
@@ -290,10 +328,10 @@
     return (unsigned char*)(__attribute__((address_space(1))) unsigned char*)(((unsigned long long)hi << 32) | (unsigned long long)lo);
 }
 template <int MODE>
-__device__ __forceinline__ void transpose_item(const float* W, int K, int N, bf16* WT, bf16* WT2, int row_off, LAS float* scr, int item, int lane) {
+__device__ __forceinline__ void transpose_item(const float* W, int K, int N, bf16* WT, bf16* WT2, int row_off, const float* gain  , LAS float* scr, int item, int lane) {
     const int nblk = N / 32, kb = item / nblk, nb = item % nblk, k0 = 64 * kb, n0 = 32 * nb;
 #pragma unroll 8
-    for (int i = 0; i < 32; ++i) { const int kk = 2 * i + (lane >> 5); scr[kk * 33 + (lane & 31)] = W[(size_t)(k0 + kk) * N + n0 + (lane & 31)]; }
+    for (int i = 0; i < 32; ++i) { const int kk = 2 * i + (lane >> 5); const float gk = gain ? gain[k0 + kk] : 1.0f; scr[kk * 33 + (lane & 31)] = W[(size_t)(k0 + kk) * N + n0 + (lane & 31)] * gk; }
     LDS_WAIT(); asm volatile("" ::: "memory");
     bf16* dst = WT; int r0 = row_off + n0;
     if (MODE == 1) { const int h = n0 >> 8, w = n0 & 255; if (w < 128) { dst = WT; r0 = h * 128 + w; } else { dst = WT2; r0 = h * 128 + w - 128; } }
@@ -464,37 +502,38 @@
 #define SEAM(k) do { if (BOTH(k)) GRID_BAR(); } while (0)
 #define INP(k) ((const float*)ldptr(lds, (k)))
 #define PHASE_IDS() int tid = threadIdx.x; asm volatile("" : "+v"(tid)); const int lane = tid & 63, gtid = cid * (NWAVES * 64) + tid; (void)lane; (void)gtid
-#define PHASE_PTRS() PHASE_IDS(); unsigned char* ws = ldptr(lds, 27); float* X = (float*)ldptr(lds, 26); unsigned char* W = ws + WS_W; bf16* XN = (bf16*)(ws + WS_XN); unsigned char* BIG = ws + WS_BIG; (void)X; (void)W; (void)XN; (void)BIG
+#define PHASE_PTRS() PHASE_IDS(); unsigned char* ws = ldptr(lds, 27); bf16* XB = (bf16*)(ws + WS_XB); float* SS = (float*)(ws + WS_SSP); unsigned char* W = ws + WS_W; bf16* XN = (bf16*)(ws + WS_XN); unsigned char* BIG = ws + WS_BIG; (void)XB; (void)SS; (void)W; (void)XN; (void)BIG
 
     for (int layer = 0; layer < DEPTH; ++layer) {
         const int pb = layer * PH_PER_LAYER;
         const bool odd = (layer & 1) != 0; const int eo = layer >> 1;
 
         if (((PHM >> 0) & 1) && IN(pb + 0)) {
+            _Pragma("nounroll") for (int rep_ = 0; rep_ < ((((DBL) >> 0) & 1) ? 2 : 1); ++rep_) {
             PHASE_PTRS();
             LAS float* scr = (LAS float*)(lds + RING_OFF + wave * 16384);
             bf16* W_mixa = (bf16*)(W + W_MIXA); bf16* W_mixb = (bf16*)(W + W_MIXB); bf16* W_wkv = (bf16*)(W + W_WKV);
             int it = gw;
-#define TR_JOB(MODE, Wsrc, KK, NN, DST, DST2, ROWOFF) { const int n_items = ((KK) / 64) * ((NN) / 32); for (; it < n_items; it += NGW) transpose_item<MODE>((Wsrc), (KK), (NN), (DST), (DST2), (ROWOFF), scr, it, lane); it -= n_items; }
+#define TR_JOB(MODE, Wsrc, KK, NN, DST, DST2, ROWOFF, GAIN) { const int n_items = ((KK) / 64) * ((NN) / 32); const float* gain_ = (GAIN); for (; it < n_items; it += NGW) transpose_item<MODE>((Wsrc), (KK), (NN), (DST), (DST2), (ROWOFF), gain_, scr, it, lane); it -= n_items; }
             if (!odd) {
-                TR_JOB(0, INP(8) + (size_t)eo * D * AB_IN, D, AB_IN, W_mixa, W_mixa, 0);
-                TR_JOB(0, INP(13) + (size_t)eo * D * D, D, D, W_mixb, W_mixb, 0);
+                TR_JOB(0, INP(8) + (size_t)eo * D * AB_IN, D, AB_IN, W_mixa, W_mixa, 0, INP(3) + (size_t)layer * D);
+                TR_JOB(0, INP(13) + (size_t)eo * D * D, D, D, W_mixb, W_mixb, 0, nullptr);
             } else {
-                TR_JOB(0, INP(14) + (size_t)eo * D * C_IN, D, C_IN, W_mixa, W_mixa, 0);
-                TR_JOB(0, INP(17) + (size_t)eo * 512 * 3072, 512, 3072, (bf16*)(W + W_UQ), (bf16*)(W + W_UQ), 0);
-                TR_JOB(1, INP(18) + (size_t)eo * 256 * 4096, 256, 4096, (bf16*)(W + W_UK), (bf16*)(W + W_UV), 0);
-                TR_JOB(0, INP(19) + (size_t)eo * D * D, D, D, W_mixb, W_mixb, 0);
-            }
-            TR_JOB(0, INP(21) + (size_t)layer * D * D, D, D, W_wkv, W_wkv, 0);
-            TR_JOB(0, INP(22) + (size_t)layer * D * D, D, D, W_wkv, W_wkv, D);
-            TR_JOB(0, INP(23) + (size_t)layer * D * D, D, D, (bf16*)(W + W_WO), (bf16*)(W + W_WO), 0);
-            TR_JOB(0, INP(24) + (size_t)layer * D * DFF, D, DFF, (bf16*)(W + W_W1), (bf16*)(W + W_W1), 0);
-            TR_JOB(0, INP(25) + (size_t)layer * DFF * D, DFF, D, (bf16*)(W + W_W2), (bf16*)(W + W_W2), 0);
+                TR_JOB(0, INP(14) + (size_t)eo * D * C_IN, D, C_IN, W_mixa, W_mixa, 0, INP(3) + (size_t)layer * D);
+                TR_JOB(0, INP(17) + (size_t)eo * 512 * 3072, 512, 3072, (bf16*)(W + W_UQ), (bf16*)(W + W_UQ), 0, nullptr);
+                TR_JOB(1, INP(18) + (size_t)eo * 256 * 4096, 256, 4096, (bf16*)(W + W_UK), (bf16*)(W + W_UV), 0, nullptr);
+                TR_JOB(0, INP(19) + (size_t)eo * D * D, D, D, W_mixb, W_mixb, 0, nullptr);
+            }
+            TR_JOB(0, INP(21) + (size_t)layer * D * D, D, D, W_wkv, W_wkv, 0, nullptr);
+            TR_JOB(0, INP(22) + (size_t)layer * D * D, D, D, W_wkv, W_wkv, D, nullptr);
+            TR_JOB(0, INP(23) + (size_t)layer * D * D, D, D, (bf16*)(W + W_WO), (bf16*)(W + W_WO), 0, nullptr);
+            TR_JOB(0, INP(24) + (size_t)layer * D * DFF, D, DFF, (bf16*)(W + W_W1), (bf16*)(W + W_W1), 0, INP(6) + (size_t)layer * D);
+            TR_JOB(0, INP(25) + (size_t)layer * DFF * D, DFF, D, (bf16*)(W + W_W2), (bf16*)(W + W_W2), 0, nullptr);
 #undef TR_JOB
             {
-                const float* wq = INP(20) + (size_t)layer * D * D; v4u* dst = (v4u*)(W + W_WQ);
-                for (int i = gtid; i < D * D / 8; i += GT) { const f32x4 a = ((const f32x4*)wq)[2 * i], b = ((const f32x4*)wq)[2 * i + 1];
-                    v4u o; o.x = pk2(a.x, a.y); o.y = pk2(a.z, a.w); o.z = pk2(b.x, b.y); o.w = pk2(b.z, b.w); dst[i] = o; }
+                const float* wq = INP(20) + (size_t)layer * D * D; v4u* dst = (v4u*)(W + W_WQ); const float* gq = INP(4) + (size_t)layer * D;
+                for (int i = gtid; i < D * D / 8; i += GT) { const f32x4 a = ((const f32x4*)wq)[2 * i], b = ((const f32x4*)wq)[2 * i + 1]; const float gk = gq[i >> 8];
+                    v4u o; o.x = pk2(a.x * gk, a.y * gk); o.y = pk2(a.z * gk, a.w * gk); o.z = pk2(b.x * gk, b.y * gk); o.w = pk2(b.z * gk, b.w * gk); dst[i] = o; }
             }
             if (!odd) {
                 const float* wsp = INP(10) + (size_t)eo * 8 * 128 * 128; bf16* WSM = (bf16*)(ws + WS_WSM);
@@ -508,17 +547,28 @@
                     ROPE[(size_t)row * 64 + fi] = __builtin_amdgcn_cosf(fr); ROPE[(size_t)row * 64 + 32 + fi] = __builtin_amdgcn_sinf(fr); }
             }
             norm_rows_bf16(INP(1), INP(5) + (size_t)layer * D, (bf16*)(ws + WS_MEMN), MMEM, gw, NGW, lane);
-            norm_rows_bf16((layer == 0) ? INP(0) : (const float*)X, INP(3) + (size_t)layer * D, XN, M, gw, NGW, lane);
+            if (layer == 0) {
+                const float* xin = INP(0);
+                for (int m = gw; m < M; m += NGW) {
+                    const f32x4* xr = (const f32x4*)(xin + (size_t)m * D) + lane; v2u* o8 = (v2u*)(XB + (size_t)m * D) + lane; float sq = 0.f;
+#pragma unroll
+                    for (int j = 0; j < 8; ++j) { const f32x4 v = xr[64 * j]; v2u w; w.x = pk2(v.x, v.y); w.y = pk2(v.z, v.w); o8[64 * j] = w;
+                        sq += (bflo(w.x) * bflo(w.x) + bfhi(w.x) * bfhi(w.x)) + (bflo(w.y) * bflo(w.y) + bfhi(w.y) * bfhi(w.y)); }
+                    sq = wave_sum(sq); if (lane < 32) SS[2 * SSP_SLOT + (size_t)m * 32 + lane] = (lane == 0) ? sq : 0.f;
+                }
+            }
             __syncthreads();
         }
+        }
         SEAM(pb + 0);
 
         if (((PHM >> 1) & 1) && IN(pb + 1)) {
+            _Pragma("nounroll") for (int rep_ = 0; rep_ < ((((DBL) >> 1) & 1) ? 2 : 1); ++rep_) {
             {
                 PHASE_PTRS();
-                pg8::Gemm g{XN, (const bf16*)(W + W_MIXA), D, D, D, M / 256, odd ? C_INP / 256 : AB_IN / 256, 1, 1, 0, 0, 0, 0};
+                pg8::Gemm g{XB, (const bf16*)(W + W_MIXA), D, D, D, M / 256, odd ? C_INP / 256 : AB_IN / 256, 1, 1, 0, 0, 0, 0};
                 pg8::Order S; S.init(g, G, cid);
-                pg8::Epi<pg8::EP_BF16> E{(void*)BIG, nullptr, odd ? C_INP : AB_IN, 256, 0, 0, 0, 0, 1.f};
+                pg8::Epi<pg8::EP_BF16> E{(void*)BIG, SS + 2 * SSP_SLOT, odd ? C_INP : AB_IN, 256, 0, 0, 0, 0, 1.f};
                 pg8::gemm_phase<pg8::Epi<pg8::EP_BF16>, true>(lds + RING_OFF, g, S, E);
             }
             {
@@ -529,9 +579,11 @@
                 pg8::gemm_phase<pg8::Epi<pg8::EP_BF16>, true>(lds + RING_OFF, g, S, E);
             }
         }
+        }
         SEAM(pb + 1);
 
         if (((PHM >> 2) & 1) && IN(pb + 2)) {
+            _Pragma("nounroll") for (int rep_ = 0; rep_ < ((((DBL) >> 2) & 1) ? 2 : 1); ++rep_) {
             if (!odd) {
                 PHASE_PTRS();
                 const bf16* Z = (const bf16*)BIG; const bf16* WSM = (const bf16*)(ws + WS_WSM);
@@ -651,9 +703,11 @@
                 pg8::gemm_phase<pg8::Epi<pg8::EP_BF16>, true>(lds + RING_OFF, g, S, E);
             }
         }
+        }
         SEAM(pb + 2);
 
         if (((PHM >> 3) & 1) && odd && IN(pb + 3)) {
+            _Pragma("nounroll") for (int rep_ = 0; rep_ < ((((DBL) >> 3) & 1) ? 2 : 1); ++rep_) {
             {
                 PHASE_PTRS();
                 pg8::Gemm g{(const bf16*)(BIG + B_CQN), (const bf16*)(W + W_UQ), 512, 512, 512, M / 256, 3072 / 256, 1, 1, 0, 0, 0, 0};
@@ -676,9 +730,11 @@
                 pg8::gemm_phase<pg8::Epi<pg8::EP_BF16>, true>(lds + RING_OFF, g, S, E);
             }
         }
+        }
         if (odd) SEAM(pb + 3);
 
         if (((PHM >> 5) & 1) && odd && IN(pb + 5)) {
+            _Pragma("nounroll") for (int rep_ = 0; rep_ < ((((DBL) >> 5) & 1) ? 2 : 1); ++rep_) {
             PHASE_PTRS();
             const att::T t{(const bf16*)(BIG + B_Q), (const bf16*)(BIG + B_KN), (const bf16*)(BIG + B_KR), (const bf16*)(BIG + B_VT), XN, (const float*)(ws + WS_ROPE)};
             for (int idx = cid; idx < 1024; idx += G) {
@@ -687,30 +743,33 @@
                 att::unit(lds + RING_OFF, t, b, h, 7 - p, tid, wave, lane);
             }
         }
+        }
         if (odd) SEAM(pb + 5);
 
         if (((PHM >> 6) & 1) && IN(pb + 6)) {
+            _Pragma("nounroll") for (int rep_ = 0; rep_ < ((((DBL) >> 6) & 1) ? 2 : 1); ++rep_) {
             PHASE_PTRS();
             pg8::Gemm g{XN, (const bf16*)(W + W_MIXB), D, D, D, M / 256, D / 256, 1, 1, 0, 0, 0, 0};
             pg8::Order S; S.init(g, G, cid);
-            pg8::Epi<pg8::EP_RESID> E{(void*)X, (layer == 0) ? INP(0) : (const float*)X, D, 256, 0, 0, 0, 0, 1.f};
+            pg8::Epi<pg8::EP_RESID> E{(void*)XB, SS + 0 * SSP_SLOT, D, 256, 0, 0, 0, 0, rep_ ? 0.f : 1.f};
             pg8::gemm_phase<pg8::Epi<pg8::EP_RESID>, true>(lds + RING_OFF, g, S, E);
         }
+        }
         SEAM(pb + 6);
 
-        if (((PHM >> 7) & 1) && IN(pb + 7)) { PHASE_PTRS(); norm_rows_bf16(X, INP(4) + (size_t)layer * D, XN, M, gw, NGW, lane); }
-        SEAM(pb + 7);
-
         if (((PHM >> 8) & 1) && IN(pb + 8)) {
+            _Pragma("nounroll") for (int rep_ = 0; rep_ < ((((DBL) >> 8) & 1) ? 2 : 1); ++rep_) {
             PHASE_PTRS();
-            pg8::Gemm g{XN, (const bf16*)(ws + WS_WQKT), D, D, D, SEQ / 256, 1024 / 256, 1, BATCH, 0, (long)SEQ * D, 0, (long)1024 * D};
+            pg8::Gemm g{XB, (const bf16*)(ws + WS_WQKT), D, D, D, SEQ / 256, 1024 / 256, 1, BATCH, 0, (long)SEQ * D, 0, (long)1024 * D};
             pg8::Order S; S.init(g, G, cid);
-            pg8::Epi<pg8::EP_F32S> E{(void*)(BIG + B_S), nullptr, 1024, 256, 0, SEQ, 0, 0, 0.04419417382415922f};
+            pg8::Epi<pg8::EP_F32S> E{(void*)(BIG + B_S), SS + 0 * SSP_SLOT, 1024, 256, 0, SEQ, 0, 0, 0.04419417382415922f};
             pg8::gemm_phase<pg8::Epi<pg8::EP_F32S>, true>(lds + RING_OFF, g, S, E);
         }
+        }
         SEAM(pb + 8);
 
         if (((PHM >> 9) & 1) && IN(pb + 9)) {
+            _Pragma("nounroll") for (int rep_ = 0; rep_ < ((((DBL) >> 9) & 1) ? 2 : 1); ++rep_) {
             PHASE_PTRS();
             const float* Sm = (const float*)(BIG + B_S); bf16* P = (bf16*)(BIG + B_P);
             for (int m = gw; m < M; m += NGW) {
@@ -725,50 +784,54 @@
                 }
             }
         }
+        }
         SEAM(pb + 9);
 
         if (((PHM >> 10) & 1) && IN(pb + 10)) {
+            _Pragma("nounroll") for (int rep_ = 0; rep_ < ((((DBL) >> 10) & 1) ? 2 : 1); ++rep_) {
             PHASE_PTRS();
             pg8::Gemm g{(const bf16*)(BIG + B_P), (const bf16*)(ws + WS_VWOT), 1024, 1024, 1024, SEQ / 256, D / 256, 1, BATCH, 0, (long)SEQ * 1024, 0, (long)D * 1024};
             pg8::Order S; S.init(g, G, cid);
-            pg8::Epi<pg8::EP_RESID> E{(void*)X, X, D, 256, 0, SEQ, 0, 0, 1.f};
+            pg8::Epi<pg8::EP_RESID> E{(void*)XB, SS + 1 * SSP_SLOT, D, 256, 0, SEQ, 0, 0, rep_ ? 0.f : 1.f};
             pg8::gemm_phase<pg8::Epi<pg8::EP_RESID>, true>(lds + RING_OFF, g, S, E);
         }
+        }
         SEAM(pb + 10);
 
-        if (((PHM >> 11) & 1) && IN(pb + 11)) { PHASE_PTRS(); norm_rows_bf16(X, INP(6) + (size_t)layer * D, XN, M, gw, NGW, lane); }
-        SEAM(pb + 11);
-
         if (((PHM >> 12) & 1) && IN(pb + 12)) {
+            _Pragma("nounroll") for (int rep_ = 0; rep_ < ((((DBL) >> 12) & 1) ? 2 : 1); ++rep_) {
             PHASE_PTRS();
-            pg8::Gemm g{XN, (const bf16*)(W + W_W1), D, D, D, M / 256, DFF / 256, 1, 1, 0, 0, 0, 0};
+            pg8::Gemm g{XB, (const bf16*)(W + W_W1), D, D, D, M / 256, DFF / 256, 1, 1, 0, 0, 0, 0};
             pg8::Order S; S.init(g, G, cid);
-            pg8::Epi<pg8::EP_RELU2> E{(void*)BIG, nullptr, DFF, 256, 0, 0, 0, 0, 1.f};
+            pg8::Epi<pg8::EP_RELU2> E{(void*)BIG, SS + 1 * SSP_SLOT, DFF, 256, 0, 0, 0, 0, 1.f};
             pg8::gemm_phase<pg8::Epi<pg8::EP_RELU2>, true>(lds + RING_OFF, g, S, E);
         }
+        }
         SEAM(pb + 12);
 
         if (((PHM >> 13) & 1) && IN(pb + 13)) {
+            _Pragma("nounroll") for (int rep_ = 0; rep_ < ((((DBL) >> 13) & 1) ? 2 : 1); ++rep_) {
             PHASE_PTRS();
             pg8::Gemm g{(const bf16*)BIG, (const bf16*)(W + W_W2), DFF, DFF, DFF, M / 256, D / 256, 1, 1, 0, 0, 0, 0};
             pg8::Order S; S.init(g, G, cid);
-            pg8::Epi<pg8::EP_RESID> E{(void*)X, X, D, 256, 0, 0, 0, 0, 1.f};
+            pg8::Epi<pg8::EP_RESID> E{(void*)XB, SS + 2 * SSP_SLOT, D, 256, 0, 0, 0, 0, rep_ ? 0.f : 1.f};
             pg8::gemm_phase<pg8::Epi<pg8::EP_RESID>, true>(lds + RING_OFF, g, S, E);
+        }
         }
         if (IN(pb + 13) && IN(pb + PH_PER_LAYER)) GRID_BAR();
     }
 
     if (((PHM >> 16) & 1) && IN(PH_FINAL)) {
         PHASE_PTRS();
-        const float* gain = INP(7);
+        const float* gain = INP(7); float* OUT = (float*)ldptr(lds, 26); const float* ssl = SS + 2 * SSP_SLOT;
         for (int m = gw; m < M; m += NGW) {
-            f32x4* xr = (f32x4*)(X + (size_t)m * D) + lane;
-            f32x4 v[8]; float s = 0.f;
-#pragma unroll
-            for (int j = 0; j < 8; ++j) { v[j] = xr[64 * j]; s += (v[j].x * v[j].x + v[j].y * v[j].y) + (v[j].z * v[j].z + v[j].w * v[j].w); }
-            const float r = 1.0f / sqrtf(wave_sum(s) * (1.0f / D) + RMS_EPS);
-#pragma unroll
-            for (int j = 0; j < 8; ++j) { const f32x4 gv = ((const f32x4*)gain)[lane + 64 * j]; xr[64 * j] = v[j] * r * gv; }
+            const float r = __builtin_amdgcn_rsqf(wave_sum(lane < 32 ? ssl[(size_t)m * 32 + lane] : 0.f) * (1.0f / D) + RMS_EPS);
+            const v4u* xr = (const v4u*)(XB + (size_t)m * D) + lane; f32x4* orow = (f32x4*)(OUT + (size_t)m * D);
+#pragma unroll
+            for (int j = 0; j < 4; ++j) { const v4u w = xr[64 * j]; const int c = 8 * (lane + 64 * j);
+                const f32x4 g0 = *(const f32x4*)(gain + c), g1 = *(const f32x4*)(gain + c + 4);
+                orow[(c >> 2)] = (f32x4){bflo(w.x) * r * g0.x, bfhi(w.x) * r * g0.y, bflo(w.y) * r * g0.z, bfhi(w.y) * r * g0.w};
+                orow[(c >> 2) + 1] = (f32x4){bflo(w.z) * r * g1.x, bfhi(w.z) * r * g1.y, bflo(w.w) * r * g1.z, bfhi(w.w) * r * g1.w}; }
         }
     }
 #undef IN
@@ -796,7 +859,7 @@
 #if MK_PER_PHASE
     for (int p = 0; p < PH_TOTAL; ++p) {
         const int k = p % PH_PER_LAYER, layer = p / PH_PER_LAYER;
-        if (p < PH_FINAL) { if (k == 4 || k > 13) continue; if (!(layer & 1) && (k == 3 || k == 5)) continue; }
+        if (p < PH_FINAL) { if (k == 4 || k == 7 || k == 11 || k > 13) continue; if (!(layer & 1) && (k == 3 || k == 5)) continue; }
         a.ph_lo = p; a.ph_hi = p + 1;
         hipLaunchKernelGGL(trunk_fwd, dim3(grid), dim3(NWAVES * 64), LDS_BYTES, stream, a);
     }
```

Result: faster. 14.69 ms (-5.6%).
